# Kernel tuning notes

Hardware: AMD Instinct MI355X
Metric: run time of the kernel (lower is better)

The kernel has to match this reference:

```python
"""Hybrid decoder trunk: DEPTH layers, each
  x += 1/2 * postnorm(SwiGLU(prenorm(x)))            (macaron half-step FFN #1)
  x +=       postnorm(HybridMix(prenorm(x)))         (parallel head-group token mixing)
  x += 1/2 * postnorm(SwiGLU(prenorm(x)))            (macaron half-step FFN #2)
HybridMix: one combined input projection whose columns are partitioned among four
parallel head groups (each GROUP_W = D_MODEL/4 wide, 4 heads/channel-groups of 64):
  A  short gated conv:   B * conv3(C * h)
  B  chunked gMLP spatial gating: u * (tril(W_s) v + b) over 128-position chunks
  C  RWKV-7 time mixing (data-dependent decay, vector-valued in-context learning rate)
  D  Conformer conv module: GLU -> depthwise conv31 -> LayerNorm -> swish
Group outputs are concatenated and sent through one output projection.
Input x: (BATCH, SEQ, D_MODEL) float32. Output: (BATCH, SEQ, D_MODEL).
All mixers are causal (position t reads positions <= t).
"""
import jax, jax.numpy as jnp
from jax import lax

D_MODEL = 1024
BATCH = 8
SEQ = 2048
DEPTH = 2

N_MIXERS = 4
GROUP_W = D_MODEL // N_MIXERS
HEAD_DIM = 64
N_HEADS = GROUP_W // HEAD_DIM
D_FF = 2816
FFN_RESID = 0.5
SC_WIDTH = 3
CHUNK = 128
CM_WIDTH = 31
RANK_W = 32
RANK_A = 32
RANK_G = 64
A_COLS = 3 * GROUP_W
B_COLS = 2 * GROUP_W
C_COLS = 3 * GROUP_W + RANK_W + RANK_A + RANK_G
D_COLS = 2 * GROUP_W
IN_COLS = A_COLS + B_COLS + C_COLS + D_COLS
RMS_EPS = 1e-6
LN_EPS = 1e-5
GN_EPS = 1e-5 * HEAD_DIM


def rms_norm(x, g):
    xf = x.astype(jnp.float32)
    y = xf * lax.rsqrt(jnp.mean(xf * xf, axis=-1, keepdims=True) + RMS_EPS)
    return (y * g.astype(jnp.float32)).astype(x.dtype)


def layer_norm(x, g, b, eps=LN_EPS):
    xf = x.astype(jnp.float32)
    mu = jnp.mean(xf, axis=-1, keepdims=True)
    var = jnp.mean(jnp.square(xf - mu), axis=-1, keepdims=True)
    y = (xf - mu) * lax.rsqrt(var + eps) * g.astype(jnp.float32) + b.astype(jnp.float32)
    return y.astype(x.dtype)


def swiglu(h, w_gate, w_up, w_down):
    return (jax.nn.silu(h @ w_gate) * (h @ w_up)) @ w_down


def token_shift(t):
    return jnp.pad(t, ((0, 0), (1, 0), (0, 0)))[:, :-1, :]


def causal_depthwise_conv(x, w):
    K, C = w.shape
    return lax.conv_general_dilated(
        x, w[:, None, :].astype(x.dtype), window_strides=(1,), padding=[(K - 1, 0)],
        dimension_numbers=("NWC", "WIO", "NWC"), feature_group_count=C)


def spatial_gating(u, v, w_s, b_s, ln_w, ln_b):
    Bsz, S, G = v.shape
    v = layer_norm(v, ln_w, ln_b)
    v = v.reshape(Bsz, S // CHUNK, CHUNK, N_HEADS, G // N_HEADS)
    w = w_s * jnp.tril(jnp.ones((CHUNK, CHUNK), w_s.dtype))
    s = jnp.einsum("hts,bnshd->bnthd", w, v) + b_s.T[None, None, :, :, None]
    return u * s.reshape(Bsz, S, G)


def rwkv7_recurrence(r, w, k, v, a, b):
    Bsz, S, H, N = r.shape
    seq = tuple(jnp.swapaxes(t.astype(jnp.float32), 0, 1) for t in (r, w, k, v, a, b))

    def step(state, inp):
        r_t, w_t, k_t, v_t, a_t, b_t = inp
        sa = jnp.einsum("bhij,bhj->bhi", state, a_t)
        state = (state * w_t[:, :, None, :] + sa[..., None] * b_t[:, :, None, :]
                 + v_t[..., None] * k_t[:, :, None, :])
        y = jnp.einsum("bhij,bhj->bhi", state, r_t)
        return state, y

    s0 = jnp.zeros((Bsz, H, N, N), jnp.float32)
    _, ys = lax.scan(step, s0, seq)
    return jnp.swapaxes(ys, 0, 1)


def rwkv7_time_mix(pc, mu, w0, w_up, a0, a_up, g_up, k_k, k_a, r_k, ln_w, ln_b):
    Bsz, S, _ = pc.shape
    pc = pc + (token_shift(pc) - pc) * mu
    G = GROUP_W
    r, k, v, wd, ad, gd = jnp.split(
        pc, [G, 2 * G, 3 * G, 3 * G + RANK_W, 3 * G + RANK_W + RANK_A], axis=-1)
    w_log = -jax.nn.softplus(-(w0 + jnp.tanh(wd) @ w_up)) - 0.5
    decay = jnp.exp(-jnp.exp(w_log.astype(jnp.float32)))
    a = jax.nn.sigmoid(a0 + ad @ a_up)
    g = jax.nn.sigmoid(gd) @ g_up
    heads = lambda t: t.reshape(Bsz, S, N_HEADS, HEAD_DIM)
    kk = heads(k * k_k).astype(jnp.float32)
    kk = kk / jnp.maximum(jnp.sqrt(jnp.sum(kk * kk, axis=-1, keepdims=True)), 1e-12)
    k = k * (1.0 + (a - 1.0) * k_a)
    rh, kh, vh, ah = heads(r), heads(k), heads(v), heads(a)
    o = rwkv7_recurrence(rh, heads(decay), kh, vh, -kk, kk * ah).astype(pc.dtype)
    o = layer_norm(o, ln_w.reshape(N_HEADS, HEAD_DIM), ln_b.reshape(N_HEADS, HEAD_DIM), eps=GN_EPS)
    o = o + jnp.sum(rh * kh * r_k, axis=-1, keepdims=True) * vh
    return o.reshape(Bsz, S, G) * g


def hybrid_mix(h, w_in, sc_conv_w, sg_ln_w, sg_ln_b, sg_w, sg_b,
               rk_mu, rk_w0, rk_w_up, rk_a0, rk_a_up, rk_g_up, rk_k_k, rk_k_a, rk_r_k,
               rk_ln_w, rk_ln_b, cm_conv_w, cm_conv_b, cm_ln_w, cm_ln_b, w_out):
    p = h @ w_in
    pa, pb, pc, pd = jnp.split(p, [A_COLS, A_COLS + B_COLS, A_COLS + B_COLS + C_COLS], axis=-1)
    gate_b, gate_c, xa = jnp.split(pa, 3, axis=-1)
    y_a = gate_b * causal_depthwise_conv(gate_c * xa, sc_conv_w)
    u, v = jnp.split(pb, 2, axis=-1)
    y_b = spatial_gating(u, v, sg_w, sg_b, sg_ln_w, sg_ln_b)
    y_c = rwkv7_time_mix(pc, rk_mu, rk_w0, rk_w_up, rk_a0, rk_a_up, rk_g_up,
                         rk_k_k, rk_k_a, rk_r_k, rk_ln_w, rk_ln_b)
    z1, z2 = jnp.split(pd, 2, axis=-1)
    zd = causal_depthwise_conv(z1 * jax.nn.sigmoid(z2), cm_conv_w) + cm_conv_b
    y_d = jax.nn.silu(layer_norm(zd, cm_ln_w, cm_ln_b))
    return jnp.concatenate([y_a, y_b, y_c, y_d], axis=-1) @ w_out


def setup_inputs(seed: int = 0) -> dict:
    key = jax.random.key(seed)
    ks = iter(jax.random.split(key, 48))
    nrm = lambda shape, scale: jax.random.normal(next(ks), shape, jnp.float32) * scale
    gain = lambda shape: 1.0 + 0.02 * jax.random.normal(next(ks), shape, jnp.float32)
    L, D, F, G = DEPTH, D_MODEL, D_FF, GROUP_W
    return {
        "x": nrm((BATCH, SEQ, D), 1.0),
        "ffn1_pre_g": gain((L, D)),
        "ffn1_w_gate": nrm((L, D, F), D ** -0.5),
        "ffn1_w_up": nrm((L, D, F), D ** -0.5),
        "ffn1_w_down": nrm((L, F, D), F ** -0.5),
        "ffn1_post_g": gain((L, D)),
        "mix_pre_g": gain((L, D)),
        "w_in": nrm((L, D, IN_COLS), D ** -0.5),
        "sc_conv_w": nrm((L, SC_WIDTH, G), SC_WIDTH ** -0.5),
        "sg_ln_w": gain((L, G)),
        "sg_ln_b": nrm((L, G), 0.02),
        "sg_w": nrm((L, N_HEADS, CHUNK, CHUNK), 0.5 * CHUNK ** -0.5),
        "sg_b": gain((L, N_HEADS, CHUNK)) + nrm((L, N_HEADS, CHUNK), 0.1),
        "rk_mu": jax.random.uniform(next(ks), (L, C_COLS), jnp.float32, 0.0, 1.0),
        "rk_w0": jax.random.uniform(next(ks), (L, G), jnp.float32, -6.0, 1.0),
        "rk_w_up": nrm((L, RANK_W, G), 0.1 * RANK_W ** -0.5),
        "rk_a0": nrm((L, G), 0.1),
        "rk_a_up": nrm((L, RANK_A, G), 0.1 * RANK_A ** -0.5),
        "rk_g_up": nrm((L, RANK_G, G), RANK_G ** -0.5),
        "rk_k_k": 0.85 + nrm((L, G), 0.02),
        "rk_k_a": gain((L, G)),
        "rk_r_k": nrm((L, N_HEADS, HEAD_DIM), 0.1),
        "rk_ln_w": gain((L, G)),
        "rk_ln_b": nrm((L, G), 0.02),
        "cm_conv_w": nrm((L, CM_WIDTH, G), CM_WIDTH ** -0.5),
        "cm_conv_b": nrm((L, G), 0.02),
        "cm_ln_w": gain((L, G)),
        "cm_ln_b": nrm((L, G), 0.02),
        "w_out": nrm((L, D, D), D ** -0.5),
        "mix_post_g": gain((L, D)),
        "ffn2_pre_g": gain((L, D)),
        "ffn2_w_gate": nrm((L, D, F), D ** -0.5),
        "ffn2_w_up": nrm((L, D, F), D ** -0.5),
        "ffn2_w_down": nrm((L, F, D), F ** -0.5),
        "ffn2_post_g": gain((L, D)),
    }


def reference(x, ffn1_pre_g, ffn1_w_gate, ffn1_w_up, ffn1_w_down, ffn1_post_g,
              mix_pre_g, w_in, sc_conv_w, sg_ln_w, sg_ln_b, sg_w, sg_b,
              rk_mu, rk_w0, rk_w_up, rk_a0, rk_a_up, rk_g_up, rk_k_k, rk_k_a, rk_r_k,
              rk_ln_w, rk_ln_b, cm_conv_w, cm_conv_b, cm_ln_w, cm_ln_b, w_out, mix_post_g,
              ffn2_pre_g, ffn2_w_gate, ffn2_w_up, ffn2_w_down, ffn2_post_g):
    for l in range(DEPTH):
        h = rms_norm(x, ffn1_pre_g[l])
        x = x + FFN_RESID * rms_norm(
            swiglu(h, ffn1_w_gate[l], ffn1_w_up[l], ffn1_w_down[l]), ffn1_post_g[l])
        h = rms_norm(x, mix_pre_g[l])
        m = hybrid_mix(h, w_in[l], sc_conv_w[l], sg_ln_w[l], sg_ln_b[l], sg_w[l], sg_b[l],
                       rk_mu[l], rk_w0[l], rk_w_up[l], rk_a0[l], rk_a_up[l], rk_g_up[l],
                       rk_k_k[l], rk_k_a[l], rk_r_k[l], rk_ln_w[l], rk_ln_b[l],
                       cm_conv_w[l], cm_conv_b[l], cm_ln_w[l], cm_ln_b[l], w_out[l])
        x = x + rms_norm(m, mix_post_g[l])
        h = rms_norm(x, ffn2_pre_g[l])
        x = x + FFN_RESID * rms_norm(
            swiglu(h, ffn2_w_gate[l], ffn2_w_up[l], ffn2_w_down[l]), ffn2_post_g[l])
    return x
```

## Files before the change

### kernel.hip

```cpp
#include <hip/hip_runtime.h>
#include <cstdio>
#include <cstdint>

#ifndef DBG_NO_PREP
#define DBG_NO_PREP 0
#endif
#ifndef DBG_NO_D
#define DBG_NO_D 0
#endif
#ifndef DBG_NO_B
#define DBG_NO_B 0
#endif
#ifndef DBG_NO_SCAN
#define DBG_NO_SCAN 0
#endif
#ifndef DBG_NO_GEMM
#define DBG_NO_GEMM 0
#endif
#ifndef MK_ONE_LAUNCH
#define MK_ONE_LAUNCH 1
#endif

namespace pg8 {
#define PG8_LAS __attribute__((address_space(3)))
typedef unsigned short bf16_t;
typedef short bf16x8 __attribute__((ext_vector_type(8)));
typedef float f32x4 __attribute__((ext_vector_type(4)));
typedef unsigned u32x4 __attribute__((ext_vector_type(4)));
constexpr int BM = 256, BK = 64, HALF = 128, HTB = HALF * BK * 2, STAGE_BYTES = 8 * HTB, NXCD = 8, WGM = 8;

__host__ __device__ __forceinline__ int lds_byte(int r, int c) { const int st = (r >> 4) * 2 + (c >> 5), rr = r & 15, cc = c & 31, ob = rr * 64 + cc * 2; return st * 1024 + (ob ^ (((ob >> 9) & 1) << 5)); }
__host__ __device__ __forceinline__ void stage_rc(int b, int& R, int& C) { const int st = b / 1024, sb = b % 1024, swz = sb ^ (((sb >> 9) & 1) << 5); R = (st >> 1) * 16 + swz / 64; C = (st & 1) * 32 + (swz % 64) / 2; }
__host__ __device__ __forceinline__ int perm32(int rho) { const int n = rho >> 4, i = rho & 15; return 8 * (i >> 2) + 4 * n + (i & 3); }

struct Unit { int pm, pn; };
struct Gemm { const bf16_t* A; const bf16_t* Bt; int M, N, K; };

struct StaticOrder {
    int nM, nN, nwg, G, c;
    __host__ __device__ void init(int M, int N, int G_, int c_) { nM = M / BM; nN = N / BM; nwg = nM * nN; G = G_; c = c_; }
    __host__ __device__ bool next(int i, Unit& u) const {
        const long L = (long)i * G + c; if (L >= nwg) return false;
        int wgid = (int)L; { const int q = nwg / NXCD, r = nwg % NXCD, xcd = wgid % NXCD, off = wgid / NXCD; wgid = (xcd < r ? xcd * (q + 1) : r * (q + 1) + (xcd - r) * q) + off; }
        const int nig = WGM * nN, gid = wgid / nig, fm = gid * WGM, gsz = (nM - fm) < WGM ? (nM - fm) : WGM;
        u.pm = fm + ((wgid % nig) % gsz); u.pn = (wgid % nig) / gsz; return true;
    }
    __device__ __forceinline__ void a_ready(const Unit&) const {}
    __device__ __forceinline__ void done(const Unit&) const {}
};

__device__ __forceinline__ unsigned cvt_pk_bf16(float lo, float hi) { unsigned r; asm volatile("v_cvt_pk_bf16_f32 %0, %1, %2" : "=v"(r) : "v"(lo), "v"(hi)); return r; }

struct EpiBf16 {
    static constexpr bool PERM = true, AFTER_DRAIN = false;
    bf16_t* O; int ldc;
    __device__ __forceinline__ void operator()(const f32x4 (&acc)[2][2][4][2], const Unit& u, int wr, int wc, int fr, int fq) const {
        const int row0 = u.pm * BM + wr * 64 + fr; const int col0 = u.pn * BM + wc * 32 + 8 * fq;
#pragma unroll
        for (int ai = 0; ai < 2; ++ai)
#pragma unroll
            for (int m = 0; m < 4; ++m) { bf16_t* rowp = O + (size_t)(row0 + ai * HALF + m * 16) * ldc + col0;
#pragma unroll
                for (int bj = 0; bj < 2; ++bj) { const f32x4 v0 = acc[ai][bj][m][0], v1 = acc[ai][bj][m][1];
                    u32x4 w; w.x = cvt_pk_bf16(v0[0], v0[1]); w.y = cvt_pk_bf16(v0[2], v0[3]); w.z = cvt_pk_bf16(v1[0], v1[1]); w.w = cvt_pk_bf16(v1[2], v1[3]);
                    *(u32x4*)(rowp + bj * HALF) = w; } }
    }
};
__device__ __forceinline__ float silu_f(float x) { return x * __builtin_amdgcn_rcpf(1.0f + __expf(-x)); }
struct EpiSwiGLU {
    static constexpr bool PERM = true, AFTER_DRAIN = false;
    bf16_t* O; int ldc;
    __device__ __forceinline__ void operator()(const f32x4 (&acc)[2][2][4][2], const Unit& u, int wr, int wc, int fr, int fq) const {
        const int row0 = u.pm * BM + wr * 64 + fr; const int col0 = u.pn * HALF + wc * 32 + 8 * fq;
#pragma unroll
        for (int ai = 0; ai < 2; ++ai)
#pragma unroll
            for (int m = 0; m < 4; ++m) { bf16_t* rowp = O + (size_t)(row0 + ai * HALF + m * 16) * ldc + col0;
                const f32x4 g0 = acc[ai][0][m][0], g1 = acc[ai][0][m][1], u0 = acc[ai][1][m][0], u1 = acc[ai][1][m][1];
                float h[8];
#pragma unroll
                for (int e = 0; e < 4; ++e) { h[e] = silu_f(g0[e]) * u0[e]; h[4 + e] = silu_f(g1[e]) * u1[e]; }
                u32x4 w; w.x = cvt_pk_bf16(h[0], h[1]); w.y = cvt_pk_bf16(h[2], h[3]); w.z = cvt_pk_bf16(h[4], h[5]); w.w = cvt_pk_bf16(h[6], h[7]);
                *(u32x4*)rowp = w; }
    }
};

template <class Epi, class Sched, bool ALIGN_EPI = false, bool SP2 = false>
__device__ __forceinline__ void gemm_phase(PG8_LAS unsigned char* lds, const Gemm g, const Sched& S, const Epi& E, const int tid) {
    const int wid = __builtin_amdgcn_readfirstlane(tid >> 6), lane = tid & 63, wr = wid >> 2, wc = wid & 3, fr = lane & 15, fq = lane >> 4;
    const int K = g.K, nt = K / BK;
    unsigned voffA[2], voffB[2];
#pragma unroll
    for (int i = 0; i < 2; ++i) { int R, C; stage_rc(tid * 16 + i * 8192, R, C); const int Rb = Epi::PERM ? ((R & ~31) + perm32(R & 31)) : R;
        voffA[i] = (unsigned)(R * K + C) * 2u; voffB[i] = (unsigned)(Rb * K + C) * 2u; }
    const size_t kstep = (size_t)(BK * 2);
    const size_t hstep = (size_t)HALF * K * 2;
    const size_t tstep = 2 * hstep;
    const unsigned ldsw = (unsigned)wid * 1024u;
    const int aoff = lds_byte(wr * 64 + fr, fq * 8), boff = lds_byte(wc * 32 + fr, fq * 8);
#define PG8_SA(b, h) (((b) * 2 + (h)) * HTB)
#define PG8_SB(b, h) ((4 + (b) * 2 + (h)) * HTB)
#define PG8_STAGE(bufoff, gbase, voff) do { _Pragma("unroll") for (int _i = 0; _i < 2; ++_i) \
        __builtin_amdgcn_global_load_lds((const unsigned*)((const char*)(gbase) + (voff)[_i]), (PG8_LAS unsigned*)(lds + (bufoff) + ldsw + _i * 8192), 16, 0, 0); } while (0)
#define PG8_LDA(dst, b, h) do { _Pragma("unroll") for (int m = 0; m < 4; ++m) _Pragma("unroll") for (int k = 0; k < 2; ++k) dst[m][k] = *(const PG8_LAS bf16x8*)(lds + PG8_SA(b, h) + aoff + m * 2048 + k * 1024); } while (0)
#define PG8_LDB(dst, b, h) do { _Pragma("unroll") for (int n = 0; n < 2; ++n) _Pragma("unroll") for (int k = 0; k < 2; ++k) dst[n][k] = *(const PG8_LAS bf16x8*)(lds + PG8_SB(b, h) + boff + n * 2048 + k * 1024); } while (0)
#define PG8_MMA(ai, bj, At, Bt) do { __builtin_amdgcn_s_setprio(1); _Pragma("unroll") for (int m = 0; m < 4; ++m) _Pragma("unroll") for (int n = 0; n < 2; ++n) _Pragma("unroll") for (int k = 0; k < 2; ++k) \
        acc[ai][bj][m][n] = __builtin_amdgcn_mfma_f32_16x16x32_bf16(Bt[n][k], At[m][k], acc[ai][bj][m][n], 0, 0, 0); __builtin_amdgcn_s_setprio(0); } while (0)
#define PG8_WAIT_V(n) asm volatile("s_waitcnt vmcnt(" #n ")" ::: "memory")
#define PG8_WAIT_L(n) asm volatile("s_waitcnt lgkmcnt(" #n ")" ::: "memory")
#define PG8_BAR __builtin_amdgcn_s_barrier()
#define PG8_SCHED __builtin_amdgcn_sched_barrier(0)
    Unit cur, nxt; int ui = 0;
    if (!S.next(0, cur)) return;
    f32x4 acc[2][2][4][2];
#pragma unroll
    for (int a = 0; a < 2; ++a)
#pragma unroll
        for (int b = 0; b < 2; ++b)
#pragma unroll
            for (int m = 0; m < 4; ++m)
#pragma unroll
                for (int n = 0; n < 2; ++n) acc[a][b][m][n] = (f32x4){0.f, 0.f, 0.f, 0.f};
    bf16x8 At[4][2], B0[2][2], B1[2][2];
    const char* cA = (const char*)g.A + (size_t)cur.pm * tstep; const char* cB = (const char*)g.Bt + (size_t)cur.pn * tstep;
    S.a_ready(cur);
    if constexpr (SP2) {
        PG8_STAGE(PG8_SB(0, 0), cB, voffB); PG8_STAGE(PG8_SB(0, 1), cB + hstep, voffB); PG8_STAGE(PG8_SA(0, 0), cA, voffA); PG8_STAGE(PG8_SA(0, 1), cA + hstep, voffA);
        if (wr == 1) PG8_BAR;
        PG8_WAIT_V(2); PG8_BAR;
        PG8_STAGE(PG8_SB(1, 0), cB + kstep, voffB); PG8_STAGE(PG8_SA(1, 0), cA + kstep, voffA); PG8_STAGE(PG8_SB(1, 1), cB + hstep + kstep, voffB);
        PG8_WAIT_V(6); PG8_BAR;
    } else {
        PG8_STAGE(PG8_SB(0, 0), cB, voffB); PG8_STAGE(PG8_SA(0, 0), cA, voffA); PG8_STAGE(PG8_SB(0, 1), cB + hstep, voffB); PG8_STAGE(PG8_SA(0, 1), cA + hstep, voffA);
        if (wr == 1) PG8_BAR;
        PG8_WAIT_V(4); PG8_BAR;
        PG8_STAGE(PG8_SB(1, 0), cB + kstep, voffB); PG8_STAGE(PG8_SA(1, 0), cA + kstep, voffA); PG8_STAGE(PG8_SB(1, 1), cB + hstep + kstep, voffB);
        PG8_WAIT_V(6); PG8_BAR;
    }
    for (;;) {
        const bool has_next = S.next(ui + 1, nxt);
        const char* nA = has_next ? (const char*)g.A + (size_t)nxt.pm * tstep : cA; const char* nB = has_next ? (const char*)g.Bt + (size_t)nxt.pn * tstep : cB;
        for (int t = 0; t < nt; t += 2) {
            const bool last = (t == nt - 2);
            const char* a1 = cA + (size_t)(t + 1) * kstep;
            const char* a2 = last ? nA : cA + (size_t)(t + 2) * kstep; const char* b2 = last ? nB : cB + (size_t)(t + 2) * kstep;
            const char* a3 = a2 + kstep; const char* b3 = b2 + kstep;
            if (last && has_next) S.a_ready(nxt);
            if constexpr (SP2) {
            PG8_LDB(B0, 0, 0); PG8_LDB(B1, 0, 1); PG8_SCHED; PG8_LDA(At, 0, 0); PG8_STAGE(PG8_SA(1, 1), a1 + hstep, voffA);
            PG8_WAIT_V(8); PG8_WAIT_L(0); PG8_BAR; PG8_MMA(0, 0, At, B0); PG8_MMA(0, 1, At, B1); PG8_BAR; PG8_SCHED;
            PG8_LDA(At, 0, 1); PG8_STAGE(PG8_SB(0, 0), b2, voffB); PG8_STAGE(PG8_SB(0, 1), b2 + hstep, voffB); PG8_STAGE(PG8_SA(0, 0), a2, voffA);
            PG8_WAIT_V(8); PG8_WAIT_L(0); PG8_BAR; PG8_MMA(1, 0, At, B0); PG8_MMA(1, 1, At, B1); PG8_BAR; PG8_SCHED;
            PG8_LDB(B0, 1, 0); PG8_LDB(B1, 1, 1); PG8_SCHED; PG8_LDA(At, 1, 0); PG8_STAGE(PG8_SA(0, 1), a2 + hstep, voffA);
            PG8_WAIT_V(8); PG8_WAIT_L(0); PG8_BAR; PG8_MMA(0, 0, At, B0); PG8_MMA(0, 1, At, B1); PG8_BAR; PG8_SCHED;
            PG8_LDA(At, 1, 1); PG8_STAGE(PG8_SB(1, 0), b3, voffB); PG8_STAGE(PG8_SB(1, 1), b3 + hstep, voffB); PG8_STAGE(PG8_SA(1, 0), a3, voffA);
            PG8_WAIT_V(8); PG8_WAIT_L(0); PG8_BAR; PG8_MMA(1, 0, At, B0); PG8_MMA(1, 1, At, B1); PG8_BAR; PG8_SCHED;
            } else {
            PG8_LDB(B0, 0, 0); PG8_SCHED; PG8_LDA(At, 0, 0); PG8_STAGE(PG8_SA(1, 1), a1 + hstep, voffA);
            PG8_WAIT_L(8); PG8_BAR; PG8_WAIT_L(0); PG8_MMA(0, 0, At, B0); PG8_BAR; PG8_SCHED;
            PG8_LDB(B1, 0, 1); PG8_STAGE(PG8_SB(0, 0), b2, voffB);
            PG8_BAR; PG8_WAIT_L(0); PG8_MMA(0, 1, At, B1); PG8_BAR;
            PG8_LDA(At, 0, 1); PG8_STAGE(PG8_SA(0, 0), a2, voffA);
            PG8_BAR; PG8_WAIT_L(0); PG8_MMA(1, 0, At, B0); PG8_BAR; PG8_SCHED;
            PG8_STAGE(PG8_SB(0, 1), b2 + hstep, voffB);
            PG8_WAIT_V(6); PG8_BAR; PG8_MMA(1, 1, At, B1); PG8_BAR;
            PG8_LDB(B0, 1, 0); PG8_SCHED; PG8_LDA(At, 1, 0); PG8_STAGE(PG8_SA(0, 1), a2 + hstep, voffA);
            PG8_WAIT_L(8); PG8_BAR; PG8_WAIT_L(0); PG8_MMA(0, 0, At, B0); PG8_BAR; PG8_SCHED;
            PG8_LDB(B1, 1, 1); PG8_STAGE(PG8_SB(1, 0), b3, voffB);
            PG8_BAR; PG8_WAIT_L(0); PG8_MMA(0, 1, At, B1); PG8_BAR;
            PG8_LDA(At, 1, 1); PG8_STAGE(PG8_SA(1, 0), a3, voffA);
            PG8_BAR; PG8_WAIT_L(0); PG8_MMA(1, 0, At, B0); PG8_BAR; PG8_SCHED;
            PG8_STAGE(PG8_SB(1, 1), b3 + hstep, voffB);
            PG8_WAIT_V(6); PG8_BAR; PG8_MMA(1, 1, At, B1); PG8_BAR;
            }
        }
        if constexpr (ALIGN_EPI) { if (wr == 0) PG8_BAR; }
        if constexpr (!Epi::AFTER_DRAIN) { E(acc, cur, wr, wc, fr, fq); S.done(cur); }
        if (!has_next) break;
#pragma unroll
        for (int a = 0; a < 2; ++a)
#pragma unroll
            for (int b = 0; b < 2; ++b)
#pragma unroll
                for (int m = 0; m < 4; ++m)
#pragma unroll
                    for (int n = 0; n < 2; ++n) acc[a][b][m][n] = (f32x4){0.f, 0.f, 0.f, 0.f};
        cur = nxt; cA = nA; cB = nB; ++ui;
        if constexpr (ALIGN_EPI) { if (wr == 1) PG8_BAR; }
    }
    PG8_WAIT_V(0);
    if constexpr (!ALIGN_EPI) { if (wr == 0) PG8_BAR; }
    PG8_BAR;
#undef PG8_SA
#undef PG8_SB
#undef PG8_STAGE
#undef PG8_LDA
#undef PG8_LDB
#undef PG8_MMA
#undef PG8_WAIT_V
#undef PG8_WAIT_L
#undef PG8_BAR
#undef PG8_SCHED
}
}

constexpr int NWAVES = 8;
constexpr int BATCH = 8, SEQ = 2048, DM = 1024, M = BATCH * SEQ, DFF = 2816, DEPTH = 2;
constexpr int GW = 256, NH = 4, HD = 64;
constexpr int INC = 2688, INP = 2816;
constexpr int CA = 0, CB = 768, CC = 1280, CD = 2176;
constexpr float RMS_EPS = 1e-6f, LN_EPS = 1e-5f, GN_EPS = 1e-5f * 64.f;

enum { I_X = 0, I_F1PRE, I_F1G, I_F1U, I_F1D, I_F1POST, I_MIXPRE, I_WIN, I_SCW, I_SGLNW, I_SGLNB, I_SGW, I_SGB, I_MU, I_W0, I_WUP, I_A0, I_AUP, I_GUP, I_KK, I_KA, I_RK,
       I_RLNW, I_RLNB, I_CMW, I_CMB, I_CMLNW, I_CMLNB, I_WOUT, I_MIXPOST, I_F2PRE, I_F2G, I_F2U, I_F2D, I_F2POST, N_IN };

constexpr size_t MiB = 1u << 20;
constexpr size_t WS_CTL = 0, CTL_ZERO_BYTES = 1 * MiB;
constexpr size_t WS_WGU1 = 1 * MiB;
constexpr size_t WS_WD1 = 12 * MiB;
constexpr size_t WS_WIN = WS_WD1 + 5 * MiB + MiB / 2;
constexpr size_t WS_WOUT = 23 * MiB;
constexpr size_t WS_WGU2 = 25 * MiB;
constexpr size_t WS_WD2 = 36 * MiB;
constexpr size_t WS_PH = 42 * MiB;
constexpr size_t WS_HB = 130 * MiB;
constexpr size_t WS_Y = 162 * MiB;
constexpr size_t WS_G = WS_Y, WS_V = WS_Y + 8 * MiB, WS_BONUS = WS_Y + 16 * MiB;
constexpr size_t WS_REC = 194 * MiB;
constexpr size_t WS_GY = 219 * MiB;
constexpr size_t WS_HYV = 227 * MiB;
constexpr size_t WS_ST0 = 243 * MiB;
constexpr size_t WS_END = 251 * MiB;
constexpr int CW_BAR = 4096;

constexpr int RING_BYTES = 131072;
constexpr int LDSCTL_OFF = 145408, MISC_OFF = LDSCTL_OFF + 320;
constexpr int LDS_BYTES = 147456;

#define GAS __attribute__((address_space(1)))
#define LAS __attribute__((address_space(3)))
typedef unsigned short bf16;
typedef unsigned v4u __attribute__((ext_vector_type(4)));
typedef unsigned v2u __attribute__((ext_vector_type(2)));
typedef float f32x4 __attribute__((ext_vector_type(4)));
typedef float f32x16 __attribute__((ext_vector_type(16)));
typedef short bf16x8 __attribute__((ext_vector_type(8)));
typedef GAS unsigned gu32;
#define LDS_WAIT() asm volatile("s_waitcnt lgkmcnt(0)" ::: "memory")
#define VM_WAIT() asm volatile("s_waitcnt vmcnt(0)" ::: "memory")
__device__ __forceinline__ unsigned f2bf(float f) { unsigned u = __builtin_bit_cast(unsigned, f); return (u + 0x7fffu + ((u >> 16) & 1u)) >> 16; }
__device__ __forceinline__ unsigned pk2(float lo, float hi) { return f2bf(lo) | (f2bf(hi) << 16); }
__device__ __forceinline__ float bf2f(unsigned h) { return __builtin_bit_cast(float, h << 16); }
__device__ __forceinline__ float bflo(unsigned w) { return __builtin_bit_cast(float, w << 16); }
__device__ __forceinline__ float bfhi(unsigned w) { return __builtin_bit_cast(float, w & 0xffff0000u); }
__device__ __forceinline__ float sigmoid_f(float x) { return __builtin_amdgcn_rcpf(1.0f + __expf(-x)); }

#define XB_TMO      128
#define XB_XCNT(j)  (256  + 64 * (j))
#define XB_XSUB(j)  (1280 + 64 * (j))
#define XB_XGEN(j)  (2304 + 64 * (j))
#define XB_TOP      3328
#define XB_TOPGEN   3392
#define XCD_BAR_WORDS 3456
#define XB_SPIN_CAP (1u << 20)
__device__ __forceinline__ unsigned xb_ld(unsigned* p)              { return __hip_atomic_load(p, __ATOMIC_RELAXED, __HIP_MEMORY_SCOPE_AGENT); }
__device__ __forceinline__ unsigned xb_add(unsigned* p, unsigned v) { return __hip_atomic_fetch_add(p, v, __ATOMIC_RELAXED, __HIP_MEMORY_SCOPE_AGENT); }
__device__ __forceinline__ unsigned xb_xcc_id() { return (unsigned)__builtin_amdgcn_s_getreg((3 << 11) | 20) & 0xFu; }
#define XB_SPIN(cond, bar) do { unsigned _sp = 0; while (cond) { __builtin_amdgcn_s_sleep(1); \
    if ((++_sp & 255u) == 0u) { if (xb_ld(&(bar)[XB_TMO])) break; if (_sp > XB_SPIN_CAP) { atomicAdd(&(bar)[XB_TMO], 1u); break; } } } } while (0)
struct XcdBarrier { unsigned* bar; unsigned x; volatile LAS unsigned* st; };
__device__ __forceinline__ XcdBarrier xcd_barrier_post(unsigned* bar, volatile LAS unsigned* st) {
    XcdBarrier b; b.bar = bar; b.x = xb_xcc_id(); b.st = st;
    if (threadIdx.x == 0) (void)xb_add(&bar[XB_XCNT(b.x)], 1u);
    return b;
}
__device__ __forceinline__ void xcd_barrier_complete(unsigned* bar, unsigned x, unsigned& nloc, unsigned& nx) {
    const unsigned G = gridDim.x * gridDim.y * gridDim.z;
    unsigned sum, cnt, mine, sp = 0u;
    for (;;) {
        sum = 0u; cnt = 0u; mine = 0u;
#pragma unroll
        for (unsigned j = 0; j < 16; ++j) { const unsigned c = xb_ld(&bar[XB_XCNT(j)]); sum += c; cnt += (c > 0u) ? 1u : 0u; mine = (j == x) ? c : mine; }
        if (sum == G) break;
        __builtin_amdgcn_s_sleep(1);
        if ((++sp & 255u) == 0u) { if (xb_ld(&bar[XB_TMO])) break; if (sp > XB_SPIN_CAP) { atomicAdd(&bar[XB_TMO], 1u); break; } }
    }
    nloc = mine > 0u ? mine : 1u; nx = cnt > 0u ? cnt : 1u;
}
__device__ __forceinline__ void xcd_barrier(const XcdBarrier& b) {
    asm volatile("s_waitcnt vmcnt(0)" ::: "memory");
    __syncthreads();
    if (threadIdx.x == 0) {
        unsigned* bar = b.bar;
        __builtin_amdgcn_s_waitcnt(0);
        unsigned nloc = b.st[0], nx = b.st[1];
        if (nloc == 0u) { xcd_barrier_complete(bar, b.x, nloc, nx); b.st[0] = nloc; b.st[1] = nx; }
        const unsigned old = xb_add(&bar[XB_XSUB(b.x)], 1u);
        const unsigned gen = old / nloc;
        if (old + 1u == (gen + 1u) * nloc) {
            __builtin_amdgcn_fence(__ATOMIC_RELEASE, "agent");
            asm volatile("s_waitcnt vmcnt(0)" ::: "memory");
            const unsigned og = xb_add(&bar[XB_TOP], 1u);
            const unsigned tg = og / nx;
            if (og + 1u == (tg + 1u) * nx) xb_add(&bar[XB_TOPGEN], 1u);
            else XB_SPIN(xb_ld(&bar[XB_TOPGEN]) == tg, bar);
            __builtin_amdgcn_fence(__ATOMIC_ACQUIRE, "agent");
            xb_add(&bar[XB_XGEN(b.x)], 1u);
            asm volatile("s_waitcnt vmcnt(0)" ::: "memory");
        } else {
            XB_SPIN(xb_ld(&bar[XB_XGEN(b.x)]) == gen, bar);
            __builtin_amdgcn_fence(__ATOMIC_ACQUIRE, "agent");
            asm volatile("s_waitcnt vmcnt(0)" ::: "memory");
        }
    }
    __syncthreads();
}

__device__ __forceinline__ float wave_sum(float v) {
#pragma unroll
    for (int o = 1; o < 64; o <<= 1) v += __shfl_xor(v, o);
    return v;
}
__device__ __forceinline__ float sum8(float v) {
    v += __builtin_bit_cast(float, __builtin_amdgcn_update_dpp(0, __builtin_bit_cast(int, v), 0xB1, 0xf, 0xf, true));
    v += __builtin_bit_cast(float, __builtin_amdgcn_update_dpp(0, __builtin_bit_cast(int, v), 0x4E, 0xf, 0xf, true));
    v += __builtin_bit_cast(float, __builtin_amdgcn_update_dpp(0, __builtin_bit_cast(int, v), 0x141, 0xf, 0xf, true));
    return v;
}

struct Ctx {
    LAS unsigned char* lds;
    int tid, lane, wave, vcu, G;
    const float* const* in;
};

__device__ __forceinline__ void transpose_item(const float* W, int K, int N, bf16* WT, int row_off, LAS float* scr, int item, int lane) {
    const int nblk = N / 32, kb = item / nblk, nb = item % nblk, k0 = 64 * kb, n0 = 32 * nb;
#pragma unroll 8
    for (int i = 0; i < 32; ++i) { const int kk = 2 * i + (lane >> 5); scr[kk * 33 + (lane & 31)] = W[(size_t)(k0 + kk) * N + n0 + (lane & 31)]; }
    LDS_WAIT(); asm volatile("" ::: "memory");
    const int c = lane & 7;
#pragma unroll
    for (int j = 0; j < 4; ++j) { const int n = (lane >> 3) + 8 * j; const LAS float* s = scr + (8 * c) * 33 + n;
        v4u o; o.x = pk2(s[0 * 33], s[1 * 33]); o.y = pk2(s[2 * 33], s[3 * 33]); o.z = pk2(s[4 * 33], s[5 * 33]); o.w = pk2(s[6 * 33], s[7 * 33]);
        *(v4u*)(WT + (size_t)(row_off + n0 + n) * K + k0 + 8 * c) = o; }
    LDS_WAIT(); asm volatile("" ::: "memory");
}
__device__ __forceinline__ void transpose_item_gu(const float* W, bf16* WT, int up, LAS float* scr, int item, int lane) {
    const int nblk = DFF / 32, nb = item % nblk, n0 = 32 * nb;
    const int dest0 = (n0 / 128) * 256 + (n0 % 128) + up * 128;
    transpose_item(W, DM, DFF, WT, dest0 - n0, scr, item, lane);
}

struct Args { const float* in[N_IN]; float* out; unsigned char* ws; int ph_lo, ph_hi; };

__device__ __forceinline__ void convert_weights(const Args& a, int l, LAS unsigned char* lds, int gw, int NGW, int wave, int lane) {
    LAS float* scr = (LAS float*)(lds + wave * 16384);
    constexpr int I_GU = (DM / 64) * (DFF / 32), I_DN = (DFF / 64) * (DM / 32), I_IN = (DM / 64) * (INC / 32), I_OUT = (DM / 64) * (DM / 32);
    constexpr int NITEMS = 4 * I_GU + 2 * I_DN + I_IN + I_OUT;
    unsigned char* ws = a.ws;
    const size_t oGU = (size_t)l * DM * DFF, oIN = (size_t)l * DM * INC, oOUT = (size_t)l * DM * DM;
    for (int it = gw; it < NITEMS; it += NGW) {
        int r = it;
        if (r < I_GU) { transpose_item_gu(a.in[I_F1G] + oGU, (bf16*)(ws + WS_WGU1), 0, scr, r, lane); continue; } r -= I_GU;
        if (r < I_GU) { transpose_item_gu(a.in[I_F1U] + oGU, (bf16*)(ws + WS_WGU1), 1, scr, r, lane); continue; } r -= I_GU;
        if (r < I_GU) { transpose_item_gu(a.in[I_F2G] + oGU, (bf16*)(ws + WS_WGU2), 0, scr, r, lane); continue; } r -= I_GU;
        if (r < I_GU) { transpose_item_gu(a.in[I_F2U] + oGU, (bf16*)(ws + WS_WGU2), 1, scr, r, lane); continue; } r -= I_GU;
        if (r < I_DN) { transpose_item(a.in[I_F1D] + oGU, DFF, DM, (bf16*)(ws + WS_WD1), 0, scr, r, lane); continue; } r -= I_DN;
        if (r < I_DN) { transpose_item(a.in[I_F2D] + oGU, DFF, DM, (bf16*)(ws + WS_WD2), 0, scr, r, lane); continue; } r -= I_DN;
        if (r < I_IN) { transpose_item(a.in[I_WIN] + oIN, DM, INC, (bf16*)(ws + WS_WIN), 0, scr, r, lane); continue; } r -= I_IN;
        transpose_item(a.in[I_WOUT] + oOUT, DM, DM, (bf16*)(ws + WS_WOUT), 0, scr, r, lane);
    }
    { v4u* z = (v4u*)((bf16*)(ws + WS_WIN) + (size_t)INC * DM); const int n16 = (INP - INC) * DM * 2 / 16;
      for (int i = gw * 64 + lane; i < n16; i += NGW * 64) z[i] = (v4u){0u, 0u, 0u, 0u}; }
}

__device__ __forceinline__ void row_phase(const float* xsrc, float* xdst, const bf16* y, const float* gpost, float scale, const float* gnext, bf16* hb, int gw, int NGW, int lane) {
    for (int m = gw; m < M; m += NGW) {
        const f32x4* xr = (const f32x4*)(xsrc + (size_t)m * DM) + lane;
        f32x4 v[4];
#pragma unroll
        for (int j = 0; j < 4; ++j) v[j] = xr[64 * j];
        if (y) {
            const v2u* yr = (const v2u*)(y + (size_t)m * DM) + lane; f32x4 yv[4]; float s = 0.f;
#pragma unroll
            for (int j = 0; j < 4; ++j) { const v2u w = yr[64 * j]; yv[j] = (f32x4){bflo(w.x), bfhi(w.x), bflo(w.y), bfhi(w.y)}; s += (yv[j].x * yv[j].x + yv[j].y * yv[j].y) + (yv[j].z * yv[j].z + yv[j].w * yv[j].w); }
            const float rs = scale * __builtin_amdgcn_rsqf(wave_sum(s) * (1.f / DM) + RMS_EPS);
#pragma unroll
            for (int j = 0; j < 4; ++j) { const f32x4 g = ((const f32x4*)gpost)[64 * j + lane]; v[j] = v[j] + (yv[j] * rs) * g; }
        }
        if (y || xsrc != xdst) { f32x4* xo = (f32x4*)(xdst + (size_t)m * DM) + lane;
#pragma unroll
            for (int j = 0; j < 4; ++j) xo[64 * j] = v[j]; }
        if (gnext) {
            float s2 = 0.f;
#pragma unroll
            for (int j = 0; j < 4; ++j) s2 += (v[j].x * v[j].x + v[j].y * v[j].y) + (v[j].z * v[j].z + v[j].w * v[j].w);
            const float rs2 = __builtin_amdgcn_rsqf(wave_sum(s2) * (1.f / DM) + RMS_EPS);
            v2u* ho = (v2u*)(hb + (size_t)m * DM) + lane;
#pragma unroll
            for (int j = 0; j < 4; ++j) { const f32x4 g = ((const f32x4*)gnext)[64 * j + lane]; const f32x4 h = (v[j] * rs2) * g; v2u w; w.x = pk2(h.x, h.y); w.y = pk2(h.z, h.w); ho[64 * j] = w; }
        }
    }
}

__device__ __forceinline__ void mixA_unit(const bf16* P, const float* scw, bf16* ycat, int unit, int tid) {
    const int b = unit >> 5, t0 = (unit & 31) * 64;
    const int cp = tid & 127, tg = tid >> 7, c = 2 * cp;
    const float w0a = scw[c], w0b = scw[c + 1], w1a = scw[GW + c], w1b = scw[GW + c + 1], w2a = scw[2 * GW + c], w2b = scw[2 * GW + c + 1];
    const int ts = t0 + tg * 16;
    float g2a = 0.f, g2b = 0.f, g1a = 0.f, g1b = 0.f;
    const bf16* prow = P + (size_t)(b * SEQ) * INP;
    if (ts >= 2) { const unsigned gc = *(const unsigned*)(prow + (size_t)(ts - 2) * INP + CA + 256 + c), xa = *(const unsigned*)(prow + (size_t)(ts - 2) * INP + CA + 512 + c); g2a = bflo(gc) * bflo(xa); g2b = bfhi(gc) * bfhi(xa); }
    if (ts >= 1) { const unsigned gc = *(const unsigned*)(prow + (size_t)(ts - 1) * INP + CA + 256 + c), xa = *(const unsigned*)(prow + (size_t)(ts - 1) * INP + CA + 512 + c); g1a = bflo(gc) * bflo(xa); g1b = bfhi(gc) * bfhi(xa); }
#pragma unroll 4
    for (int i = 0; i < 16; ++i) {
        const bf16* pr = prow + (size_t)(ts + i) * INP + CA;
        const unsigned gb = *(const unsigned*)(pr + c), gc = *(const unsigned*)(pr + 256 + c), xa = *(const unsigned*)(pr + 512 + c);
        const float g0a = bflo(gc) * bflo(xa), g0b = bfhi(gc) * bfhi(xa);
        const float ya = bflo(gb) * (w0a * g2a + w1a * g1a + w2a * g0a), yb = bfhi(gb) * (w0b * g2b + w1b * g1b + w2b * g0b);
        *(unsigned*)(ycat + (size_t)(b * SEQ + ts + i) * DM + c) = pk2(ya, yb);
        g2a = g1a; g2b = g1b; g1a = g0a; g1b = g0b;
    }
}

__device__ __forceinline__ void mixD_unit(const bf16* P, const float* cw, const float* cb, const float* lnw, const float* lnb, bf16* ycat, LAS unsigned char* lds, int unit, int tid, int wave, int lane) {
    const int b = unit >> 5, t0 = (unit & 31) * 64;
    LAS float* L = (LAS float*)lds;
    const bf16* prow = P + (size_t)(b * SEQ) * INP + CD;
    for (int idx = tid; idx < 94 * 128; idx += 512) {
        const int s = idx >> 7, cp = idx & 127, tok = t0 - 30 + s; float ga = 0.f, gb = 0.f;
        if (tok >= 0) { const unsigned z1 = *(const unsigned*)(prow + (size_t)tok * INP + 2 * cp), z2 = *(const unsigned*)(prow + (size_t)tok * INP + 256 + 2 * cp);
            ga = bflo(z1) * sigmoid_f(bflo(z2)); gb = bfhi(z1) * sigmoid_f(bfhi(z2)); }
        L[s * 256 + 2 * cp] = ga; L[s * 256 + 2 * cp + 1] = gb;
    }
    __syncthreads();
    const int c = tid & 255, tg = tid >> 8;
    float w[31];
#pragma unroll
    for (int j = 0; j < 31; ++j) w[j] = cw[j * GW + c];
    const float bias = cb[c];
    float res[32];
#pragma unroll
    for (int ps = 0; ps < 2; ++ps) {
        float acc[16];
#pragma unroll
        for (int i = 0; i < 16; ++i) acc[i] = bias;
#pragma unroll
        for (int s = 0; s < 46; ++s) {
            const float gv = L[(tg * 32 + ps * 16 + s) * 256 + c];
#pragma unroll
            for (int tt = 0; tt < 16; ++tt) { const int j = s - tt; if (j >= 0 && j <= 30) acc[tt] += w[j] * gv; }
        }
#pragma unroll
        for (int i = 0; i < 16; ++i) res[ps * 16 + i] = acc[i];
        asm volatile("" ::: "memory");
    }
    __syncthreads();
#pragma unroll
    for (int tt = 0; tt < 32; ++tt) L[(tg * 32 + tt) * 256 + c] = res[tt];
    __syncthreads();
    const f32x4 gw4 = ((const f32x4*)lnw)[lane], gb4 = ((const f32x4*)lnb)[lane];
#pragma unroll 2
    for (int i = 0; i < 8; ++i) {
        const int tt = wave * 8 + i; const f32x4 z = *(const LAS f32x4*)(L + tt * 256 + 4 * lane);
        const float mean = wave_sum((z.x + z.y) + (z.z + z.w)) * (1.f / 256.f);
        const f32x4 d = z - mean; const float var = wave_sum((d.x * d.x + d.y * d.y) + (d.z * d.z + d.w * d.w)) * (1.f / 256.f);
        const float rstd = __builtin_amdgcn_rsqf(var + LN_EPS);
        f32x4 o = (d * rstd) * gw4 + gb4; o.x = pg8::silu_f(o.x); o.y = pg8::silu_f(o.y); o.z = pg8::silu_f(o.z); o.w = pg8::silu_f(o.w);
        v2u wv; wv.x = pk2(o.x, o.y); wv.y = pk2(o.z, o.w);
        *(v2u*)(ycat + (size_t)(b * SEQ + t0 + tt) * DM + 768 + 4 * lane) = wv;
    }
    __syncthreads();
}

__device__ __forceinline__ void mixB_unit(const bf16* P, const float* lnw, const float* lnb, const float* sgw, const float* sgb, bf16* ycat, LAS unsigned char* lds, int unit, int tid, int wave, int lane) {
    const int b = unit >> 4, n = unit & 15, tok0 = b * SEQ + n * 128;
    LAS bf16* VT = (LAS bf16*)lds;
    {
        const f32x4 gw4 = ((const f32x4*)lnw)[lane], gb4 = ((const f32x4*)lnb)[lane];
#pragma unroll 4
        for (int i = 0; i < 16; ++i) {
            const int s = wave * 16 + i; const v2u w = *(const v2u*)(P + (size_t)(tok0 + s) * INP + CB + 256 + 4 * lane);
            const f32x4 v = (f32x4){bflo(w.x), bfhi(w.x), bflo(w.y), bfhi(w.y)};
            const float mean = wave_sum((v.x + v.y) + (v.z + v.w)) * (1.f / 256.f);
            const f32x4 d = v - mean; const float var = wave_sum((d.x * d.x + d.y * d.y) + (d.z * d.z + d.w * d.w)) * (1.f / 256.f);
            const float rstd = __builtin_amdgcn_rsqf(var + LN_EPS);
            const f32x4 o = (d * rstd) * gw4 + gb4;
            VT[(4 * lane + 0) * 136 + s] = (bf16)f2bf(o.x); VT[(4 * lane + 1) * 136 + s] = (bf16)f2bf(o.y);
            VT[(4 * lane + 2) * 136 + s] = (bf16)f2bf(o.z); VT[(4 * lane + 3) * 136 + s] = (bf16)f2bf(o.w);
        }
    }
    __syncthreads();
    const int h = wave >> 1, rh = wave & 1, r = lane & 31, hh = lane >> 5;
#pragma unroll
    for (int ti = 0; ti < 2; ++ti) {
        const int i = ti == 0 ? rh : 3 - rh;
        f32x16 acc0, acc1;
#pragma unroll
        for (int e = 0; e < 16; ++e) { acc0[e] = 0.f; acc1[e] = 0.f; }
        const int nks = 2 * (i + 1), t = 32 * i + r;
        const float* wrow = sgw + ((size_t)h * 128 + t) * 128;
        for (int ks = 0; ks < nks; ++ks) {
            const int s0 = 16 * ks + 8 * hh;
            const f32x4 wa = *(const f32x4*)(wrow + s0), wb = *(const f32x4*)(wrow + s0 + 4);
            float wv[8] = {wa.x, wa.y, wa.z, wa.w, wb.x, wb.y, wb.z, wb.w};
            bf16x8 A;
#pragma unroll
            for (int e = 0; e < 8; ++e) A[e] = (short)f2bf((s0 + e <= t) ? wv[e] : 0.f);
            const bf16x8 B0 = *(const LAS bf16x8*)(VT + (64 * h + r) * 136 + s0), B1 = *(const LAS bf16x8*)(VT + (64 * h + 32 + r) * 136 + s0);
            acc0 = __builtin_amdgcn_mfma_f32_32x32x16_bf16(A, B0, acc0, 0, 0, 0);
            acc1 = __builtin_amdgcn_mfma_f32_32x32x16_bf16(A, B1, acc1, 0, 0, 0);
        }
#pragma unroll
        for (int reg = 0; reg < 16; ++reg) {
            const int row = (reg & 3) + 8 * (reg >> 2) + 4 * hh, tt = 32 * i + row; const size_t tok = (size_t)(tok0 + tt);
            const float bias = sgb[h * 128 + tt];
            const int c0 = 64 * h + r;
            const float u0 = bf2f(P[tok * INP + CB + c0]), u1 = bf2f(P[tok * INP + CB + c0 + 32]);
            ycat[tok * DM + 256 + c0] = (bf16)f2bf(u0 * (acc0[reg] + bias));
            ycat[tok * DM + 256 + c0 + 32] = (bf16)f2bf(u1 * (acc1[reg] + bias));
        }
    }
    __syncthreads();
}

struct RwkvW { const float *mu, *w0, *wup, *a0, *aup, *gup, *kk, *ka, *rk; };
constexpr int XS = 72, NPS = 68;
constexpr int X_AT = 0, X_RT = 9216, X_BT = 18432, X_KT = 27648, X_VT = 36864, X_BH = 46080, X_KH = 55296, X_NP = 64512, X_NK = 81920, X_MB = 91136, X_MK = 100352, X_X2 = 109568,
              X_L = 126976, X_TOT = 143360, X_END = 145408;
constexpr int X_ZT = X_BT;
constexpr int REC_BYTES = 25600;

__device__ __forceinline__ f32x16 mm64(const LAS bf16* PA, const LAS bf16* PB, int r, int hh, f32x16 acc) {
#pragma unroll
    for (int ks = 0; ks < 4; ++ks) {
        const bf16x8 av = *(const LAS bf16x8*)(PA + r * XS + 16 * ks + 8 * hh), bv = *(const LAS bf16x8*)(PB + r * XS + 16 * ks + 8 * hh);
        acc = __builtin_amdgcn_mfma_f32_32x32x16_bf16(av, bv, acc, 0, 0, 0);
    }
    return acc;
}
__device__ __forceinline__ float quad_sum(float v) {
    v += __builtin_bit_cast(float, __builtin_amdgcn_update_dpp(0, __builtin_bit_cast(int, v), 0xB1, 0xf, 0xf, true));
    v += __builtin_bit_cast(float, __builtin_amdgcn_update_dpp(0, __builtin_bit_cast(int, v), 0x4E, 0xf, 0xf, true));
    return v;
}
__device__ __forceinline__ float sx(short v) { return __builtin_bit_cast(float, (unsigned)(unsigned short)v << 16); }
#define WG_BAR() do { asm volatile("s_waitcnt vmcnt(0) lgkmcnt(0)" ::: "memory"); __builtin_amdgcn_s_barrier(); asm volatile("" ::: "memory"); } while (0)

__device__ __forceinline__ void rwkv_chunk_unit(const bf16* P, const RwkvW& W, unsigned char* ws, LAS unsigned char* lds, int unit, int tid, int wave, int lane) {
    const int b = unit >> 5, cidx = unit & 31, t0 = cidx * 64;
    const bf16* prow = P + (size_t)(b * SEQ) * INP + CC;
    LAS bf16* Lb = (LAS bf16*)(lds + X_L);
    for (int idx = tid; idx < 64 * 128; idx += 512) {
        const int tt = idx >> 7, j = idx & 127, tok = t0 + tt;
        const float cur = bf2f(prow[(size_t)tok * INP + 768 + j]); const float prev = tok > 0 ? bf2f(prow[(size_t)(tok - 1) * INP + 768 + j]) : 0.f;
        const float xs = cur + (prev - cur) * W.mu[768 + j];
        float o; if (j < 32) o = tanhf(xs); else if (j < 64) o = xs; else o = sigmoid_f(xs);
        Lb[tt * 128 + j] = (bf16)f2bf(o);
    }
    __syncthreads();
    const int tg = wave;
    LAS bf16* PAt = (LAS bf16*)(lds + X_AT); LAS bf16* PRt = (LAS bf16*)(lds + X_RT); LAS bf16* PBt = (LAS bf16*)(lds + X_BT); LAS bf16* PKt = (LAS bf16*)(lds + X_KT);
    LAS bf16* PVT = (LAS bf16*)(lds + X_VT); LAS bf16* PBH = (LAS bf16*)(lds + X_BH); LAS bf16* PKH = (LAS bf16*)(lds + X_KH);
    LAS float* PNP = (LAS float*)(lds + X_NP); LAS bf16* PNK = (LAS bf16*)(lds + X_NK); LAS bf16* PMB = (LAS bf16*)(lds + X_MB); LAS bf16* PMK = (LAS bf16*)(lds + X_MK);
    LAS float* PX2 = (LAS float*)(lds + X_X2); LAS float* PTOT = (LAS float*)(lds + X_TOT); LAS bf16* PZT = (LAS bf16*)(lds + X_ZT);
    bf16* Vg = (bf16*)(ws + WS_V); bf16* Gg = (bf16*)(ws + WS_G); float* Bon = (float*)(ws + WS_BONUS);
#pragma nounroll
    for (int h = 0; h < NH; ++h) {
        int tidh = tid; asm volatile("" : "+v"(tidh));
        const int c = tidh & 63, r = tidh & 31, hh = (tidh >> 5) & 1;
        const int ch = 64 * h + c;
        const size_t rc = (size_t)((b * NH + h) * 32 + cidx);
        unsigned char* rec = ws + WS_REC + rc * REC_BYTES;
        const size_t tokb = (size_t)(b * SEQ + t0 + 8 * tg);
        float lw8[8];
        {
            float wup[32];
#pragma unroll
            for (int j = 0; j < 32; ++j) wup[j] = W.wup[j * GW + ch];
            const float w0 = W.w0[ch];
#pragma unroll
            for (int i = 0; i < 8; ++i) {
                const LAS bf16x8* Lr = (const LAS bf16x8*)(Lb + (8 * tg + i) * 128);
                float z0 = w0, z1 = 0.f;
#pragma unroll
                for (int q = 0; q < 4; q += 2) { const bf16x8 x = Lr[q], y = Lr[q + 1];
#pragma unroll
                    for (int e = 0; e < 8; ++e) { z0 += sx(x[e]) * wup[8 * q + e]; z1 += sx(y[e]) * wup[8 * q + 8 + e]; } }
                const float nz = -(z0 + z1); const float sp = fmaxf(nz, 0.f) + log1pf(__expf(-fabsf(nz)));
                lw8[i] = -__expf(-sp - 0.5f);
                asm volatile("" ::: "memory");
            }
        }
        float lc[8]; { float run = 0.f;
#pragma unroll
            for (int i = 0; i < 8; ++i) { run += lw8[i]; lc[i] = run; } }
        PTOT[tg * 64 + c] = lc[7];
        WG_BAR();
        float off = 0.f, ltot = 0.f;
#pragma unroll
        for (int g = 0; g < 8; ++g) { const float tv = PTOT[g * 64 + c]; ltot += tv; off += (g < tg) ? tv : 0.f; }
        if (tg == 0) ((float*)(rec + 24576))[c] = __expf(ltot);
        {
            float gup[64];
#pragma unroll
            for (int j = 0; j < 64; ++j) gup[j] = W.gup[j * GW + ch];
#pragma unroll
            for (int i = 0; i < 8; ++i) {
                const LAS bf16x8* Lr = (const LAS bf16x8*)(Lb + (8 * tg + i) * 128 + 64);
                float g0 = 0.f, g1 = 0.f;
#pragma unroll
                for (int q = 0; q < 8; q += 2) { const bf16x8 x = Lr[q], y = Lr[q + 1];
#pragma unroll
                    for (int e = 0; e < 8; ++e) { g0 += sx(x[e]) * gup[8 * q + e]; g1 += sx(y[e]) * gup[8 * q + 8 + e]; } }
                Gg[(tokb + i) * GW + ch] = (bf16)f2bf(g0 + g1);
                asm volatile("" ::: "memory");
            }
        }
        {
            float aup[32];
#pragma unroll
            for (int j = 0; j < 32; ++j) aup[j] = W.aup[j * GW + ch];
            const float mur = W.mu[ch], muk = W.mu[256 + ch], muv = W.mu[512 + ch], a0 = W.a0[ch], kkc = W.kk[ch], kac = W.ka[ch], rkc = W.rk[ch];
            const int ts = t0 + 8 * tg;
            float pr = 0.f, pk = 0.f, pv = 0.f;
            if (ts > 0) { const bf16* q = prow + (size_t)(ts - 1) * INP; pr = bf2f(q[ch]); pk = bf2f(q[256 + ch]); pv = bf2f(q[512 + ch]); }
#pragma unroll
            for (int i = 0; i < 8; ++i) {
                const bf16* q = prow + (size_t)(ts + i) * INP;
                const float cr = bf2f(q[ch]), ck = bf2f(q[256 + ch]), cv = bf2f(q[512 + ch]);
                const float rr = cr + (pr - cr) * mur, k = ck + (pk - ck) * muk, v = cv + (pv - cv) * muv;
                pr = cr; pk = ck; pv = cv;
                const LAS bf16x8* Lr = (const LAS bf16x8*)(Lb + (8 * tg + i) * 128 + 32);
                float z0 = a0, z1 = 0.f;
#pragma unroll
                for (int q2 = 0; q2 < 4; q2 += 2) { const bf16x8 x = Lr[q2], y = Lr[q2 + 1];
#pragma unroll
                    for (int e = 0; e < 8; ++e) { z0 += sx(x[e]) * aup[8 * q2 + e]; z1 += sx(y[e]) * aup[8 * q2 + 8 + e]; } }
                const float asig = sigmoid_f(z0 + z1);
                float kk = k * kkc; const float nrm = sqrtf(wave_sum(kk * kk)); kk = kk / fmaxf(nrm, 1e-12f);
                const float k2 = k * (1.f + (asig - 1.f) * kac);
                const float bon = wave_sum(rr * k2 * rkc);
                const float rq = bf2f(f2bf(rr)), kq = bf2f(f2bf(k2)), kkq = bf2f(f2bf(kk)), bq = bf2f(f2bf(kk * asig));
                const unsigned vq = f2bf(v);
                Vg[(tokb + i) * GW + ch] = (bf16)vq;
                if ((tidh & 63) == 0) Bon[(tokb + i) * NH + h] = bon;
                const int t = 8 * tg + i; const float Lt = off + lc[i], Lm = Lt - lw8[i];
                const float eL = __expf(Lt), eLm = __expf(Lm), enL = __expf(-Lt), eCL = __expf(ltot - Lt);
                PAt[t * XS + c] = (bf16)f2bf(-kkq * eLm); PRt[t * XS + c] = (bf16)f2bf(rq * eL); PBt[t * XS + c] = (bf16)f2bf(bq * enL); PKt[t * XS + c] = (bf16)f2bf(kq * enL);
                PVT[c * XS + t] = (bf16)vq; PBH[c * XS + t] = (bf16)f2bf(bq * eCL); PKH[c * XS + t] = (bf16)f2bf(kq * eCL);
                asm volatile("" ::: "memory");
            }
        }
        WG_BAR();
        {
            const int prod = wave >> 1, nt = wave & 1, t = 32 * nt + r;
            const LAS bf16* PA = (prod & 1) ? PKt : PBt; const LAS bf16* PB = (prod >> 1) ? PRt : PAt;
#pragma unroll
            for (int mt = 0; mt < 2; ++mt) {
                f32x16 acc;
#pragma unroll
                for (int e = 0; e < 16; ++e) acc[e] = 0.f;
                if (mt <= nt) acc = mm64(PA + 32 * mt * XS, PB + 32 * nt * XS, r, hh, acc);
#pragma unroll
                for (int g = 0; g < 4; ++g) {
                    const int tau0 = 32 * mt + 8 * g + 4 * hh; float vv[4];
#pragma unroll
                    for (int e = 0; e < 4; ++e) { const int tau = tau0 + e; const bool keep = (prod >= 2) ? (tau <= t) : (tau < t); vv[e] = keep ? acc[4 * g + e] : 0.f; }
                    if (prod == 0) {
#pragma unroll
                        for (int e = 0; e < 4; ++e) PNP[t * NPS + e * 16 + (8 * mt + 2 * g + hh)] = vv[e];
                    } else {
                        LAS bf16* PD = (prod == 1) ? PNK : (prod == 2) ? PMB : PMK;
                        v2u w; w.x = pk2(vv[0], vv[1]); w.y = pk2(vv[2], vv[3]); *(LAS v2u*)(PD + t * XS + tau0) = w;
                    }
                }
            }
        }
        WG_BAR();
        if (wave < 4) {
            const int mt = wave >> 1, nt = wave & 1, t = 32 * nt + r;
            f32x16 acc;
#pragma unroll
            for (int e = 0; e < 16; ++e) acc[e] = 0.f;
            acc = mm64(PVT + 32 * mt * XS, PNK + 32 * nt * XS, r, hh, acc);
#pragma unroll
            for (int g = 0; g < 4; ++g) *(LAS f32x4*)(PX2 + t * NPS + 32 * mt + 8 * g + 4 * hh) = (f32x4){acc[4 * g], acc[4 * g + 1], acc[4 * g + 2], acc[4 * g + 3]};
        }
        WG_BAR();
        {
            const int col = tidh >> 2, s = tidh & 3;
            float xr[16], zr[16];
#pragma unroll
            for (int m = 0; m < 16; ++m) { zr[m] = 0.f; xr[m] = (col < 64) ? bf2f(PAt[(4 * m + s) * XS + col]) : PX2[(4 * m + s) * NPS + (col - 64)]; }
#pragma unroll
            for (int t = 0; t < 64; ++t) {
                const int nm = (t + 3) >> 2;
                float p0 = (s == (t & 3)) ? xr[t >> 2] : 0.f, p1 = 0.f;
#pragma unroll
                for (int m4 = 0; m4 < (nm + 3) / 4; ++m4) {
                    const f32x4 nv = *(const LAS f32x4*)(PNP + t * NPS + s * 16 + 4 * m4);
                    p0 += nv.x * zr[4 * m4]; if (4 * m4 + 1 < nm) p1 += nv.y * zr[4 * m4 + 1]; if (4 * m4 + 2 < nm) p0 += nv.z * zr[4 * m4 + 2]; if (4 * m4 + 3 < nm) p1 += nv.w * zr[4 * m4 + 3];
                }
                const float tot = quad_sum(p0 + p1);
                zr[t >> 2] = (s == (t & 3)) ? tot : zr[t >> 2];
            }
#pragma unroll
            for (int m = 0; m < 16; ++m) PZT[col * XS + 4 * m + s] = (bf16)f2bf(zr[m]);
        }
        WG_BAR();
        {
            const int tl = wave & 3, mt = tl >> 1, nt = tl & 1;
            f32x16 acc;
#pragma unroll
            for (int e = 0; e < 16; ++e) acc[e] = 0.f;
            if (wave < 4) {
                acc = mm64(PZT + (64 + 32 * mt) * XS, PMB + 32 * nt * XS, r, hh, acc);
                acc = mm64(PVT + 32 * mt * XS, PMK + 32 * nt * XS, r, hh, acc);
                float* hy = (float*)(ws + WS_HYV) + rc * 4096;
#pragma unroll
                for (int g = 0; g < 4; ++g) *(f32x4*)(hy + ((tl * 4 + g) * 64 + (tidh & 63)) * 4) = (f32x4){acc[4 * g], acc[4 * g + 1], acc[4 * g + 2], acc[4 * g + 3]};
#pragma unroll
                for (int e = 0; e < 16; ++e) acc[e] = 0.f;
                acc = mm64(PZT + 32 * mt * XS, PMB + 32 * nt * XS, r, hh, acc);
                bf16* gy = (bf16*)(ws + WS_GY) + rc * 4096; const int t = 32 * nt + r;
#pragma unroll
                for (int g = 0; g < 4; ++g) { const int j0 = 32 * mt + 8 * g + 4 * hh; const v2u rv = *(const LAS v2u*)(PRt + t * XS + j0);
                    v2u w; w.x = pk2(acc[4 * g] + bflo(rv.x), acc[4 * g + 1] + bfhi(rv.x)); w.y = pk2(acc[4 * g + 2] + bflo(rv.y), acc[4 * g + 3] + bfhi(rv.y)); *(v2u*)(gy + t * 64 + j0) = w; }
            } else {
                acc = mm64(PBH + 32 * mt * XS, PZT + (64 + 32 * nt) * XS, r, hh, acc);
                acc = mm64(PKH + 32 * mt * XS, PVT + 32 * nt * XS, r, hh, acc);
#pragma unroll
                for (int g = 0; g < 4; ++g) *(f32x4*)(rec + 8192 + ((tl * 4 + g) * 64 + (tidh & 63)) * 16) = (f32x4){acc[4 * g], acc[4 * g + 1], acc[4 * g + 2], acc[4 * g + 3]};
#pragma unroll
                for (int e = 0; e < 16; ++e) acc[e] = 0.f;
                acc = mm64(PZT + 32 * mt * XS, PBH + 32 * nt * XS, r, hh, acc);
#pragma unroll
                for (int g = 0; g < 4; ++g) { const int f = (nt * 2 + mt) * 2 + (g >> 1);
                    v2u w; w.x = pk2(acc[4 * g], acc[4 * g + 1]); w.y = pk2(acc[4 * g + 2], acc[4 * g + 3]); *(v2u*)(rec + f * 1024 + (tidh & 63) * 16 + (g & 1) * 8) = w; }
            }
        }
        WG_BAR();
    }
}

__device__ __forceinline__ void dma_record(const unsigned char* g, LAS unsigned char* slot, int lane) {
#pragma unroll
    for (int k = 0; k < REC_BYTES / 1024; ++k) __builtin_amdgcn_global_load_lds((const unsigned*)(g + k * 1024 + lane * 16), (LAS unsigned*)(slot + k * 1024), 16, 0, 0);
}
__device__ __forceinline__ void rwkv_scan_unit(unsigned char* ws, LAS unsigned char* lds, int bh, int wave, int lane) {
    const unsigned char* recs = ws + WS_REC + (size_t)bh * 32 * REC_BYTES;
    bf16* st0 = (bf16*)(ws + WS_ST0) + (size_t)bh * 32 * 4096;
    const int r = lane & 31, hh = lane >> 5;
    if (wave >= 1 && wave <= 5) dma_record(recs + (size_t)(wave - 1) * REC_BYTES, lds + (wave - 1) * REC_BYTES, lane);
    f32x16 S[2][2];
#pragma unroll
    for (int a = 0; a < 2; ++a)
#pragma unroll
        for (int b2 = 0; b2 < 2; ++b2)
#pragma unroll
            for (int e = 0; e < 16; ++e) S[a][b2][e] = 0.f;
#pragma nounroll
    for (int c = 0; c < 32; ++c) {
        const int sl = c % 5;
        if (wave == 1 + sl) asm volatile("s_waitcnt vmcnt(0)" ::: "memory");
        asm volatile("s_waitcnt lgkmcnt(0)" ::: "memory"); __builtin_amdgcn_s_barrier(); asm volatile("" ::: "memory");
        if (wave == 0) {
            const LAS unsigned char* slot = lds + sl * REC_BYTES;
            bf16* so = st0 + (size_t)c * 4096;
            bf16x8 Bf[2][2][2];
#pragma unroll
            for (int jt = 0; jt < 2; ++jt)
#pragma unroll
                for (int ct = 0; ct < 2; ++ct) {
#pragma unroll
                    for (int g = 0; g < 4; ++g) { v2u w; w.x = pk2(S[jt][ct][4 * g], S[jt][ct][4 * g + 1]); w.y = pk2(S[jt][ct][4 * g + 2], S[jt][ct][4 * g + 3]);
                        *(v2u*)(so + (32 * ct + r) * 64 + 32 * jt + 8 * g + 4 * hh) = w;
                        Bf[jt][ct][g >> 1][4 * (g & 1) + 0] = (short)(w.x & 0xffff); Bf[jt][ct][g >> 1][4 * (g & 1) + 1] = (short)(w.x >> 16);
                        Bf[jt][ct][g >> 1][4 * (g & 1) + 2] = (short)(w.y & 0xffff); Bf[jt][ct][g >> 1][4 * (g & 1) + 3] = (short)(w.y >> 16); }
                }
            f32x16 Sn[2][2];
#pragma unroll
            for (int jo = 0; jo < 2; ++jo) {
                f32x4 wc[4];
#pragma unroll
                for (int g = 0; g < 4; ++g) wc[g] = *(const LAS f32x4*)(slot + 24576 + (32 * jo + 8 * g + 4 * hh) * 4);
#pragma unroll
                for (int ct = 0; ct < 2; ++ct) {
                    f32x16 acc;
#pragma unroll
                    for (int g = 0; g < 4; ++g) { const f32x4 nv = *(const LAS f32x4*)(slot + 8192 + (((jo * 2 + ct) * 4 + g) * 64 + lane) * 16);
#pragma unroll
                        for (int e = 0; e < 4; ++e) acc[4 * g + e] = nv[e] + wc[g][e] * S[jo][ct][4 * g + e]; }
#pragma unroll
                    for (int jt = 0; jt < 2; ++jt)
#pragma unroll
                        for (int s2 = 0; s2 < 2; ++s2) { const bf16x8 av = *(const LAS bf16x8*)(slot + ((jo * 2 + jt) * 2 + s2) * 1024 + lane * 16);
                            acc = __builtin_amdgcn_mfma_f32_32x32x16_bf16(av, Bf[jt][ct][s2], acc, 0, 0, 0); }
                    Sn[jo][ct] = acc;
                }
            }
#pragma unroll
            for (int a = 0; a < 2; ++a)
#pragma unroll
                for (int b2 = 0; b2 < 2; ++b2) S[a][b2] = Sn[a][b2];
        } else if (c >= 1 && c + 4 < 32 && wave == 1 + ((c + 4) % 5)) {
            dma_record(recs + (size_t)(c + 4) * REC_BYTES, lds + ((c + 4) % 5) * REC_BYTES, lane);
        }
    }
    asm volatile("s_waitcnt vmcnt(0) lgkmcnt(0)" ::: "memory"); __builtin_amdgcn_s_barrier(); asm volatile("" ::: "memory");
}

__device__ __forceinline__ void rwkv_out_unit(const unsigned char* ws, const float* lnw, const float* lnb, bf16* ycat, int unit, int wave, int lane) {
    const int b = unit >> 5, cidx = unit & 31, h = wave >> 1, nt = wave & 1, r = lane & 31, hh = lane >> 5;
    const size_t rc = (size_t)((b * NH + h) * 32 + cidx);
    const bf16* st0 = (const bf16*)(ws + WS_ST0) + rc * 4096; const bf16* gy = (const bf16*)(ws + WS_GY) + rc * 4096; const float* hy = (const float*)(ws + WS_HYV) + rc * 4096;
    const bf16* Vg = (const bf16*)(ws + WS_V); const bf16* Gg = (const bf16*)(ws + WS_G); const float* Bon = (const float*)(ws + WS_BONUS);
    f32x16 acc[2];
#pragma unroll
    for (int mt = 0; mt < 2; ++mt) {
#pragma unroll
        for (int g = 0; g < 4; ++g) { const f32x4 x = *(const f32x4*)(hy + (((mt * 2 + nt) * 4 + g) * 64 + lane) * 4); acc[mt][4 * g] = x.x; acc[mt][4 * g + 1] = x.y; acc[mt][4 * g + 2] = x.z; acc[mt][4 * g + 3] = x.w; }
#pragma unroll
        for (int ks = 0; ks < 4; ++ks) { const bf16x8 av = *(const bf16x8*)(st0 + (32 * mt + r) * 64 + 16 * ks + 8 * hh), bv = *(const bf16x8*)(gy + (32 * nt + r) * 64 + 16 * ks + 8 * hh);
            acc[mt] = __builtin_amdgcn_mfma_f32_32x32x16_bf16(av, bv, acc[mt], 0, 0, 0); }
    }
    float s1 = 0.f;
#pragma unroll
    for (int mt = 0; mt < 2; ++mt)
#pragma unroll
        for (int e = 0; e < 16; ++e) s1 += acc[mt][e];
    s1 += __shfl_xor(s1, 32);
    const float mean = s1 * (1.f / 64.f); float s2 = 0.f;
#pragma unroll
    for (int mt = 0; mt < 2; ++mt)
#pragma unroll
        for (int e = 0; e < 16; ++e) { const float d = acc[mt][e] - mean; s2 += d * d; }
    s2 += __shfl_xor(s2, 32);
    const float rstd = __builtin_amdgcn_rsqf(s2 * (1.f / 64.f) + GN_EPS);
    const size_t tok = (size_t)(b * SEQ + cidx * 64 + 32 * nt + r);
    const float bon = Bon[tok * NH + h];
#pragma unroll
    for (int mt = 0; mt < 2; ++mt)
#pragma unroll
        for (int g = 0; g < 4; ++g) {
            const int i0 = 64 * h + 32 * mt + 8 * g + 4 * hh;
            const f32x4 gw = *(const f32x4*)(lnw + i0), gb = *(const f32x4*)(lnb + i0);
            const v2u vv = *(const v2u*)(Vg + tok * GW + i0), gg = *(const v2u*)(Gg + tok * GW + i0);
            const float o0 = ((acc[mt][4 * g] - mean) * rstd * gw.x + gb.x + bon * bflo(vv.x)) * bflo(gg.x);
            const float o1 = ((acc[mt][4 * g + 1] - mean) * rstd * gw.y + gb.y + bon * bfhi(vv.x)) * bfhi(gg.x);
            const float o2 = ((acc[mt][4 * g + 2] - mean) * rstd * gw.z + gb.z + bon * bflo(vv.y)) * bflo(gg.y);
            const float o3 = ((acc[mt][4 * g + 3] - mean) * rstd * gw.w + gb.w + bon * bfhi(vv.y)) * bfhi(gg.y);
            v2u w; w.x = pk2(o0, o1); w.y = pk2(o2, o3);
            *(v2u*)(ycat + tok * DM + 512 + i0) = w;
        }
}

constexpr int PH_PER_LAYER = 12, N_PHASES = 1 + DEPTH * PH_PER_LAYER;
__global__ void __launch_bounds__(NWAVES * 64, 2) mega_fwd(Args args) {
    extern __shared__ __attribute__((aligned(16))) unsigned char lds_raw[];
    LAS unsigned char* lds = (LAS unsigned char*)lds_raw;
    const int G = gridDim.x, bx = blockIdx.x;
    const int vcu = (G % 8 == 0) ? (bx % 8) * (G / 8) + bx / 8 : bx;
    const int NGW = G * NWAVES;
    unsigned char* ws = args.ws;
    volatile LAS unsigned* MISC = (volatile LAS unsigned*)(lds + MISC_OFF);
    for (int u = threadIdx.x; u < (LDS_BYTES - LDSCTL_OFF) / 4; u += NWAVES * 64) ((LAS unsigned*)(lds + LDSCTL_OFF))[u] = 0u;
    __syncthreads();
    XcdBarrier bar; bar.bar = (unsigned*)(ws + WS_CTL) + CW_BAR; bar.x = 0; bar.st = nullptr;
    if (MK_ONE_LAUNCH) bar = xcd_barrier_post((unsigned*)(ws + WS_CTL) + CW_BAR, MISC + 8);
    const int lo = args.ph_lo, hi = args.ph_hi;
#define IN(k) (lo <= (k) && (k) < hi)
#define SEAM(k) do { if (MK_ONE_LAUNCH && IN(k) && IN((k) + 1)) xcd_barrier(bar); } while (0)

    float* X = args.out;
    bf16* HB = (bf16*)(ws + WS_HB); bf16* PH = (bf16*)(ws + WS_PH); bf16* Y = (bf16*)(ws + WS_Y); bf16* YCAT = HB;

#pragma nounroll
    for (int p = lo; p < hi; ++p) {
        const int l = (p == 0) ? 0 : (p - 1) / PH_PER_LAYER, k = (p == 0) ? -1 : (p - 1) % PH_PER_LAYER;
        int tid = threadIdx.x; asm volatile("" : "+v"(tid));
        const int lane = tid & 63, wave = __builtin_amdgcn_readfirstlane(tid >> 6), gw = vcu * NWAVES + wave;
        if (k == 0 || k == 9) {
            pg8::Gemm g{HB, (const bf16*)(ws + (k == 0 ? WS_WGU1 : WS_WGU2)), M, 2 * DFF, DM}; pg8::StaticOrder S; S.init(M, 2 * DFF, G, bx); pg8::EpiSwiGLU E{PH, DFF};
            if (!DBG_NO_GEMM) pg8::gemm_phase<pg8::EpiSwiGLU, pg8::StaticOrder, true, true>(lds, g, S, E, tid);
        } else if (k == 1 || k == 3 || k == 7 || k == 10) {
            const bf16* A = (k == 3) ? HB : (k == 7 ? YCAT : PH);
            const size_t wo = (k == 1) ? WS_WD1 : (k == 3) ? WS_WIN : (k == 7) ? WS_WOUT : WS_WD2;
            const int N = (k == 3) ? INP : DM, K = (k == 1 || k == 10) ? DFF : DM;
            pg8::Gemm g{A, (const bf16*)(ws + wo), M, N, K}; pg8::StaticOrder S; S.init(M, N, G, bx); pg8::EpiBf16 E{(k == 3) ? PH : Y, N};
            if (!DBG_NO_GEMM) pg8::gemm_phase<pg8::EpiBf16, pg8::StaticOrder, true, true>(lds, g, S, E, tid);
        } else if (k == -1) {
            convert_weights(args, 0, lds, gw, NGW, wave, lane);
            row_phase(args.in[I_X], X, nullptr, nullptr, 0.f, args.in[I_F1PRE], HB, gw, NGW, lane);
        } else if (k == 2 || k == 8 || k == 11) {
            if (k == 11 && l + 1 < DEPTH) convert_weights(args, l + 1, lds, gw, NGW, wave, lane);
            const float* gpost = (k == 2 ? args.in[I_F1POST] : k == 8 ? args.in[I_MIXPOST] : args.in[I_F2POST]) + l * DM;
            const float* gnext = (k == 2) ? args.in[I_MIXPRE] + l * DM : (k == 8) ? args.in[I_F2PRE] + l * DM : ((l + 1 < DEPTH) ? args.in[I_F1PRE] + (l + 1) * DM : nullptr);
            row_phase(X, X, Y, gpost, k == 8 ? 1.0f : 0.5f, gnext, HB, gw, NGW, lane);
        } else if (k == 4) {
            for (int u = vcu; u < 256 + 256 + 128 + 256; u += G) {
                int ll = l; asm volatile("" : "+s"(ll)); int tid = threadIdx.x; asm volatile("" : "+v"(tid)); const int lane = tid & 63, wave = __builtin_amdgcn_readfirstlane(tid >> 6);
                if (u < 256) {
                    RwkvW RW{args.in[I_MU] + ll * 896, args.in[I_W0] + ll * GW, args.in[I_WUP] + ll * 32 * GW, args.in[I_A0] + ll * GW, args.in[I_AUP] + ll * 32 * GW, args.in[I_GUP] + ll * 64 * GW,
                             args.in[I_KK] + ll * GW, args.in[I_KA] + ll * GW, args.in[I_RK] + ll * GW};
                    if (!DBG_NO_PREP) rwkv_chunk_unit(PH, RW, ws, lds, u, tid, wave, lane); }
                else if (u < 512) { if (!DBG_NO_D) mixD_unit(PH, args.in[I_CMW] + ll * 31 * GW, args.in[I_CMB] + ll * GW, args.in[I_CMLNW] + ll * GW, args.in[I_CMLNB] + ll * GW, YCAT, lds, u - 256, tid, wave, lane); }
                else if (u < 640) { if (!DBG_NO_B) mixB_unit(PH, args.in[I_SGLNW] + ll * GW, args.in[I_SGLNB] + ll * GW, args.in[I_SGW] + (size_t)ll * NH * 128 * 128, args.in[I_SGB] + ll * NH * 128, YCAT, lds, u - 512, tid, wave, lane); }
                else mixA_unit(PH, args.in[I_SCW] + ll * 3 * GW, YCAT, u - 640, tid);
            }
        } else if (k == 5) {
            for (int u = vcu; u < BATCH * NH; u += G) { if (!DBG_NO_SCAN) rwkv_scan_unit(ws, lds, u, wave, lane); }
        } else {
            for (int u = vcu; u < M / 64; u += G) rwkv_out_unit(ws, args.in[I_RLNW] + l * GW, args.in[I_RLNB] + l * GW, YCAT, u, wave, lane);
        }
        if (MK_ONE_LAUNCH && p + 1 < hi) xcd_barrier(bar);
    }
#undef IN
#undef SEAM
}

extern "C" void kernel_launch(void* const* d_in, const int* in_sizes, int n_in, void* d_out, int out_size, void* d_ws, size_t ws_size, hipStream_t stream) {
    static int grid = 0;
    if (grid == 0) {
        if (n_in != N_IN || in_sizes[0] != M * DM || out_size != M * DM || ws_size < WS_END) { fprintf(stderr, "kernel_launch: unexpected shapes (n_in %d, in0 %d, out %d, ws %zu)\n", n_in, n_in > 0 ? in_sizes[0] : -1, out_size, ws_size); grid = -1; return; }
        int dev = 0, cus = 0, per_cu = 0;
        if (hipGetDevice(&dev) != hipSuccess || hipDeviceGetAttribute(&cus, hipDeviceAttributeMultiprocessorCount, dev) != hipSuccess) { grid = -1; return; }
        if (hipFuncSetAttribute((const void*)mega_fwd, hipFuncAttributeMaxDynamicSharedMemorySize, LDS_BYTES) != hipSuccess) { fprintf(stderr, "kernel_launch: hipFuncSetAttribute failed\n"); grid = -1; return; }
        if (hipOccupancyMaxActiveBlocksPerMultiprocessor(&per_cu, (const void*)mega_fwd, NWAVES * 64, LDS_BYTES) != hipSuccess || per_cu < 1) { fprintf(stderr, "kernel_launch: occupancy query says %d blocks per CU\n", per_cu); (void)hipGetLastError(); grid = -1; return; }
        grid = cus;
    }
    if (grid < 0) return;
    (void)hipMemsetAsync((char*)d_ws + WS_CTL, 0, CTL_ZERO_BYTES, stream);
    Args a{};
    for (int i = 0; i < N_IN; ++i) a.in[i] = (const float*)d_in[i];
    a.out = (float*)d_out; a.ws = (unsigned char*)d_ws;
#if MK_ONE_LAUNCH
    a.ph_lo = 0; a.ph_hi = N_PHASES;
    void* kargs[] = {&a};
    hipError_t e = hipLaunchCooperativeKernel((const void*)mega_fwd, dim3(grid), dim3(NWAVES * 64), kargs, LDS_BYTES, stream);
    if (e != hipSuccess) fprintf(stderr, "kernel_launch: cooperative launch failed: %s (grid %d)\n", hipGetErrorString(e), grid);
#else
    for (int p = 0; p < N_PHASES; ++p) { a.ph_lo = p; a.ph_hi = p + 1; hipLaunchKernelGGL(mega_fwd, dim3(grid), dim3(NWAVES * 64), LDS_BYTES, stream, a); }
#endif
}
```

Measured before the change: 2.191 ms.

## Unroll phase dispatch, batch mixer loads, use DPP reductions and native bf16 converts

The runtime phase switch becomes a statically unrolled per-layer sequence that reads kernel arguments from constant address space. The mixer units (A, B, D) now issue all their global loads up front, with vectorised bf16x8 loads in D. The wave reduction moves from shuffles to DPP plus readlane, bf16 packing uses the compiler conversion, and exp uses exp2. WG_BAR no longer waits on vmcnt. REP_* macros are added for repetition experiments; they default to 1.

Result: faster. 1.969 ms (-10.2%).

```diff
diff --git a/kernel.hip b/kernel.hip
--- a/kernel.hip
+++ b/kernel.hip
@@ -16,6 +16,33 @@
 #endif
 #ifndef DBG_NO_GEMM
 #define DBG_NO_GEMM 0
+#endif
+#ifndef REP_GEMM
+#define REP_GEMM 1
+#endif
+#ifndef REP_MIX
+#define REP_MIX 1
+#endif
+#ifndef REP_CH
+#define REP_CH 1
+#endif
+#ifndef REP_D
+#define REP_D 1
+#endif
+#ifndef REP_B
+#define REP_B 1
+#endif
+#ifndef REP_A
+#define REP_A 1
+#endif
+#ifndef REP_X2
+#define REP_X2 1
+#endif
+#ifndef REP_X3
+#define REP_X3 1
+#endif
+#ifndef REP_CONV
+#define REP_CONV 1
 #endif
 #ifndef MK_ONE_LAUNCH
 #define MK_ONE_LAUNCH 1
@@ -40,8 +67,8 @@
     int nM, nN, nwg, G, c;
     __host__ __device__ void init(int M, int N, int G_, int c_) { nM = M / BM; nN = N / BM; nwg = nM * nN; G = G_; c = c_; }
     __host__ __device__ bool next(int i, Unit& u) const {
-        const long L = (long)i * G + c; if (L >= nwg) return false;
-        int wgid = (int)L; { const int q = nwg / NXCD, r = nwg % NXCD, xcd = wgid % NXCD, off = wgid / NXCD; wgid = (xcd < r ? xcd * (q + 1) : r * (q + 1) + (xcd - r) * q) + off; }
+        const int L = i * G + c; if (L >= nwg) return false;
+        int wgid = L; { const int q = nwg / NXCD, r = nwg % NXCD, xcd = wgid % NXCD, off = wgid / NXCD; wgid = (xcd < r ? xcd * (q + 1) : r * (q + 1) + (xcd - r) * q) + off; }
         const int nig = WGM * nN, gid = wgid / nig, fm = gid * WGM, gsz = (nM - fm) < WGM ? (nM - fm) : WGM;
         u.pm = fm + ((wgid % nig) % gsz); u.pn = (wgid % nig) / gsz; return true;
     }
@@ -49,7 +76,8 @@
     __device__ __forceinline__ void done(const Unit&) const {}
 };
 
-__device__ __forceinline__ unsigned cvt_pk_bf16(float lo, float hi) { unsigned r; asm volatile("v_cvt_pk_bf16_f32 %0, %1, %2" : "=v"(r) : "v"(lo), "v"(hi)); return r; }
+typedef __bf16 bf16x2_t __attribute__((ext_vector_type(2))); typedef float f32x2_t __attribute__((ext_vector_type(2)));
+__device__ __forceinline__ unsigned cvt_pk_bf16(float lo, float hi) { return __builtin_bit_cast(unsigned, __builtin_convertvector((f32x2_t){lo, hi}, bf16x2_t)); }
 
 struct EpiBf16 {
     static constexpr bool PERM = true, AFTER_DRAIN = false;
@@ -249,11 +277,13 @@
 #define LDS_WAIT() asm volatile("s_waitcnt lgkmcnt(0)" ::: "memory")
 #define VM_WAIT() asm volatile("s_waitcnt vmcnt(0)" ::: "memory")
 __device__ __forceinline__ unsigned f2bf(float f) { unsigned u = __builtin_bit_cast(unsigned, f); return (u + 0x7fffu + ((u >> 16) & 1u)) >> 16; }
-__device__ __forceinline__ unsigned pk2(float lo, float hi) { return f2bf(lo) | (f2bf(hi) << 16); }
+__device__ __forceinline__ unsigned pk2(float lo, float hi) { return pg8::cvt_pk_bf16(lo, hi); }
 __device__ __forceinline__ float bf2f(unsigned h) { return __builtin_bit_cast(float, h << 16); }
+__device__ __forceinline__ float sx(short v) { return __builtin_bit_cast(float, (unsigned)(unsigned short)v << 16); }
 __device__ __forceinline__ float bflo(unsigned w) { return __builtin_bit_cast(float, w << 16); }
 __device__ __forceinline__ float bfhi(unsigned w) { return __builtin_bit_cast(float, w & 0xffff0000u); }
-__device__ __forceinline__ float sigmoid_f(float x) { return __builtin_amdgcn_rcpf(1.0f + __expf(-x)); }
+__device__ __forceinline__ float fexp(float x) { return __builtin_amdgcn_exp2f(x * 1.4426950408889634f); }
+__device__ __forceinline__ float sigmoid_f(float x) { return __builtin_amdgcn_rcpf(1.0f + fexp(-x)); }
 
 #define XB_TMO      128
 #define XB_XCNT(j)  (256  + 64 * (j))
@@ -317,9 +347,14 @@
 }
 
 __device__ __forceinline__ float wave_sum(float v) {
-#pragma unroll
-    for (int o = 1; o < 64; o <<= 1) v += __shfl_xor(v, o);
-    return v;
+    v += __builtin_bit_cast(float, __builtin_amdgcn_update_dpp(0, __builtin_bit_cast(int, v), 0xB1, 0xf, 0xf, true));
+    v += __builtin_bit_cast(float, __builtin_amdgcn_update_dpp(0, __builtin_bit_cast(int, v), 0x4E, 0xf, 0xf, true));
+    v += __builtin_bit_cast(float, __builtin_amdgcn_update_dpp(0, __builtin_bit_cast(int, v), 0x141, 0xf, 0xf, true));
+    v += __builtin_bit_cast(float, __builtin_amdgcn_update_dpp(0, __builtin_bit_cast(int, v), 0x140, 0xf, 0xf, true));
+    const int iv = __builtin_bit_cast(int, v);
+    const float a = __builtin_bit_cast(float, __builtin_amdgcn_readlane(iv, 0)), b = __builtin_bit_cast(float, __builtin_amdgcn_readlane(iv, 16)),
+                c = __builtin_bit_cast(float, __builtin_amdgcn_readlane(iv, 32)), d = __builtin_bit_cast(float, __builtin_amdgcn_readlane(iv, 48));
+    return (a + b) + (c + d);
 }
 __device__ __forceinline__ float sum8(float v) {
     v += __builtin_bit_cast(float, __builtin_amdgcn_update_dpp(0, __builtin_bit_cast(int, v), 0xB1, 0xf, 0xf, true));
@@ -354,22 +389,23 @@
 
 struct Args { const float* in[N_IN]; float* out; unsigned char* ws; int ph_lo, ph_hi; };
 
-__device__ __forceinline__ void convert_weights(const Args& a, int l, LAS unsigned char* lds, int gw, int NGW, int wave, int lane) {
+#define CAS __attribute__((address_space(4)))
+#define KARG(ka, i) (*(const float* const CAS*)((ka) + 8 * (i)))
+__device__ __forceinline__ void convert_weights(const CAS char* ka, unsigned char* ws, int l, LAS unsigned char* lds, int gw, int NGW, int wave, int lane) {
     LAS float* scr = (LAS float*)(lds + wave * 16384);
     constexpr int I_GU = (DM / 64) * (DFF / 32), I_DN = (DFF / 64) * (DM / 32), I_IN = (DM / 64) * (INC / 32), I_OUT = (DM / 64) * (DM / 32);
     constexpr int NITEMS = 4 * I_GU + 2 * I_DN + I_IN + I_OUT;
-    unsigned char* ws = a.ws;
     const size_t oGU = (size_t)l * DM * DFF, oIN = (size_t)l * DM * INC, oOUT = (size_t)l * DM * DM;
     for (int it = gw; it < NITEMS; it += NGW) {
         int r = it;
-        if (r < I_GU) { transpose_item_gu(a.in[I_F1G] + oGU, (bf16*)(ws + WS_WGU1), 0, scr, r, lane); continue; } r -= I_GU;
-        if (r < I_GU) { transpose_item_gu(a.in[I_F1U] + oGU, (bf16*)(ws + WS_WGU1), 1, scr, r, lane); continue; } r -= I_GU;
-        if (r < I_GU) { transpose_item_gu(a.in[I_F2G] + oGU, (bf16*)(ws + WS_WGU2), 0, scr, r, lane); continue; } r -= I_GU;
-        if (r < I_GU) { transpose_item_gu(a.in[I_F2U] + oGU, (bf16*)(ws + WS_WGU2), 1, scr, r, lane); continue; } r -= I_GU;
-        if (r < I_DN) { transpose_item(a.in[I_F1D] + oGU, DFF, DM, (bf16*)(ws + WS_WD1), 0, scr, r, lane); continue; } r -= I_DN;
-        if (r < I_DN) { transpose_item(a.in[I_F2D] + oGU, DFF, DM, (bf16*)(ws + WS_WD2), 0, scr, r, lane); continue; } r -= I_DN;
-        if (r < I_IN) { transpose_item(a.in[I_WIN] + oIN, DM, INC, (bf16*)(ws + WS_WIN), 0, scr, r, lane); continue; } r -= I_IN;
-        transpose_item(a.in[I_WOUT] + oOUT, DM, DM, (bf16*)(ws + WS_WOUT), 0, scr, r, lane);
+        if (r < I_GU) { transpose_item_gu(KARG(ka, I_F1G) + oGU, (bf16*)(ws + WS_WGU1), 0, scr, r, lane); continue; } r -= I_GU;
+        if (r < I_GU) { transpose_item_gu(KARG(ka, I_F1U) + oGU, (bf16*)(ws + WS_WGU1), 1, scr, r, lane); continue; } r -= I_GU;
+        if (r < I_GU) { transpose_item_gu(KARG(ka, I_F2G) + oGU, (bf16*)(ws + WS_WGU2), 0, scr, r, lane); continue; } r -= I_GU;
+        if (r < I_GU) { transpose_item_gu(KARG(ka, I_F2U) + oGU, (bf16*)(ws + WS_WGU2), 1, scr, r, lane); continue; } r -= I_GU;
+        if (r < I_DN) { transpose_item(KARG(ka, I_F1D) + oGU, DFF, DM, (bf16*)(ws + WS_WD1), 0, scr, r, lane); continue; } r -= I_DN;
+        if (r < I_DN) { transpose_item(KARG(ka, I_F2D) + oGU, DFF, DM, (bf16*)(ws + WS_WD2), 0, scr, r, lane); continue; } r -= I_DN;
+        if (r < I_IN) { transpose_item(KARG(ka, I_WIN) + oIN, DM, INC, (bf16*)(ws + WS_WIN), 0, scr, r, lane); continue; } r -= I_IN;
+        transpose_item(KARG(ka, I_WOUT) + oOUT, DM, DM, (bf16*)(ws + WS_WOUT), 0, scr, r, lane);
     }
     { v4u* z = (v4u*)((bf16*)(ws + WS_WIN) + (size_t)INC * DM); const int n16 = (INP - INC) * DM * 2 / 16;
       for (int i = gw * 64 + lane; i < n16; i += NGW * 64) z[i] = (v4u){0u, 0u, 0u, 0u}; }
@@ -409,16 +445,18 @@
     const int cp = tid & 127, tg = tid >> 7, c = 2 * cp;
     const float w0a = scw[c], w0b = scw[c + 1], w1a = scw[GW + c], w1b = scw[GW + c + 1], w2a = scw[2 * GW + c], w2b = scw[2 * GW + c + 1];
     const int ts = t0 + tg * 16;
-    float g2a = 0.f, g2b = 0.f, g1a = 0.f, g1b = 0.f;
-    const bf16* prow = P + (size_t)(b * SEQ) * INP;
-    if (ts >= 2) { const unsigned gc = *(const unsigned*)(prow + (size_t)(ts - 2) * INP + CA + 256 + c), xa = *(const unsigned*)(prow + (size_t)(ts - 2) * INP + CA + 512 + c); g2a = bflo(gc) * bflo(xa); g2b = bfhi(gc) * bfhi(xa); }
-    if (ts >= 1) { const unsigned gc = *(const unsigned*)(prow + (size_t)(ts - 1) * INP + CA + 256 + c), xa = *(const unsigned*)(prow + (size_t)(ts - 1) * INP + CA + 512 + c); g1a = bflo(gc) * bflo(xa); g1b = bfhi(gc) * bfhi(xa); }
-#pragma unroll 4
+    const bf16* prow = P + (size_t)(b * SEQ) * INP + CA;
+    unsigned gb[16], gc[18], xa[18];
+#pragma unroll
+    for (int i = 0; i < 18; ++i) { const int tk = ts - 2 + i;
+        if (tk >= 0) { gc[i] = *(const unsigned*)(prow + (size_t)tk * INP + 256 + c); xa[i] = *(const unsigned*)(prow + (size_t)tk * INP + 512 + c); } else { gc[i] = 0u; xa[i] = 0u; } }
+#pragma unroll
+    for (int i = 0; i < 16; ++i) gb[i] = *(const unsigned*)(prow + (size_t)(ts + i) * INP + c);
+    float g2a = bflo(gc[0]) * bflo(xa[0]), g2b = bfhi(gc[0]) * bfhi(xa[0]), g1a = bflo(gc[1]) * bflo(xa[1]), g1b = bfhi(gc[1]) * bfhi(xa[1]);
+#pragma unroll
     for (int i = 0; i < 16; ++i) {
-        const bf16* pr = prow + (size_t)(ts + i) * INP + CA;
-        const unsigned gb = *(const unsigned*)(pr + c), gc = *(const unsigned*)(pr + 256 + c), xa = *(const unsigned*)(pr + 512 + c);
-        const float g0a = bflo(gc) * bflo(xa), g0b = bfhi(gc) * bfhi(xa);
-        const float ya = bflo(gb) * (w0a * g2a + w1a * g1a + w2a * g0a), yb = bfhi(gb) * (w0b * g2b + w1b * g1b + w2b * g0b);
+        const float g0a = bflo(gc[i + 2]) * bflo(xa[i + 2]), g0b = bfhi(gc[i + 2]) * bfhi(xa[i + 2]);
+        const float ya = bflo(gb[i]) * (w0a * g2a + w1a * g1a + w2a * g0a), yb = bfhi(gb[i]) * (w0b * g2b + w1b * g1b + w2b * g0b);
         *(unsigned*)(ycat + (size_t)(b * SEQ + ts + i) * DM + c) = pk2(ya, yb);
         g2a = g1a; g2b = g1b; g1a = g0a; g1b = g0b;
     }
@@ -428,11 +466,18 @@
     const int b = unit >> 5, t0 = (unit & 31) * 64;
     LAS float* L = (LAS float*)lds;
     const bf16* prow = P + (size_t)(b * SEQ) * INP + CD;
-    for (int idx = tid; idx < 94 * 128; idx += 512) {
-        const int s = idx >> 7, cp = idx & 127, tok = t0 - 30 + s; float ga = 0.f, gb = 0.f;
-        if (tok >= 0) { const unsigned z1 = *(const unsigned*)(prow + (size_t)tok * INP + 2 * cp), z2 = *(const unsigned*)(prow + (size_t)tok * INP + 256 + 2 * cp);
-            ga = bflo(z1) * sigmoid_f(bflo(z2)); gb = bfhi(z1) * sigmoid_f(bfhi(z2)); }
-        L[s * 256 + 2 * cp] = ga; L[s * 256 + 2 * cp + 1] = gb;
+    {
+        bf16x8 z1v[6], z2v[6];
+#pragma unroll
+        for (int q = 0; q < 6; ++q) { const int idx = tid + 512 * q, s = idx >> 5, c8 = (idx & 31) * 8, tok = t0 - 30 + s;
+            if (idx < 94 * 32 && tok >= 0) { z1v[q] = *(const bf16x8*)(prow + (size_t)tok * INP + c8); z2v[q] = *(const bf16x8*)(prow + (size_t)tok * INP + 256 + c8); }
+            else { for (int e = 0; e < 8; ++e) { z1v[q][e] = 0; z2v[q][e] = 0; } } }
+#pragma unroll
+        for (int q = 0; q < 6; ++q) { const int idx = tid + 512 * q, s = idx >> 5, c8 = (idx & 31) * 8;
+            if (idx < 94 * 32) { float g[8];
+#pragma unroll
+                for (int e = 0; e < 8; ++e) g[e] = sx(z1v[q][e]) * sigmoid_f(sx(z2v[q][e]));
+                *(LAS f32x4*)(L + s * 256 + c8) = (f32x4){g[0], g[1], g[2], g[3]}; *(LAS f32x4*)(L + s * 256 + c8 + 4) = (f32x4){g[4], g[5], g[6], g[7]}; } }
     }
     __syncthreads();
     const int c = tid & 255, tg = tid >> 8;
@@ -478,17 +523,26 @@
     const int b = unit >> 4, n = unit & 15, tok0 = b * SEQ + n * 128;
     LAS bf16* VT = (LAS bf16*)lds;
     {
-        const f32x4 gw4 = ((const f32x4*)lnw)[lane], gb4 = ((const f32x4*)lnb)[lane];
-#pragma unroll 4
+        float gwv[4], gbv[4];
+#pragma unroll
+        for (int e = 0; e < 4; ++e) { gwv[e] = lnw[lane + 64 * e]; gbv[e] = lnb[lane + 64 * e]; }
+        unsigned short vin[16][4];
+#pragma unroll
+        for (int i = 0; i < 16; ++i)
+#pragma unroll
+            for (int e = 0; e < 4; ++e) vin[i][e] = P[(size_t)(tok0 + wave * 16 + i) * INP + CB + 256 + lane + 64 * e];
+#pragma unroll
         for (int i = 0; i < 16; ++i) {
-            const int s = wave * 16 + i; const v2u w = *(const v2u*)(P + (size_t)(tok0 + s) * INP + CB + 256 + 4 * lane);
-            const f32x4 v = (f32x4){bflo(w.x), bfhi(w.x), bflo(w.y), bfhi(w.y)};
-            const float mean = wave_sum((v.x + v.y) + (v.z + v.w)) * (1.f / 256.f);
-            const f32x4 d = v - mean; const float var = wave_sum((d.x * d.x + d.y * d.y) + (d.z * d.z + d.w * d.w)) * (1.f / 256.f);
-            const float rstd = __builtin_amdgcn_rsqf(var + LN_EPS);
-            const f32x4 o = (d * rstd) * gw4 + gb4;
-            VT[(4 * lane + 0) * 136 + s] = (bf16)f2bf(o.x); VT[(4 * lane + 1) * 136 + s] = (bf16)f2bf(o.y);
-            VT[(4 * lane + 2) * 136 + s] = (bf16)f2bf(o.z); VT[(4 * lane + 3) * 136 + s] = (bf16)f2bf(o.w);
+            const int s = wave * 16 + i; float v[4];
+#pragma unroll
+            for (int e = 0; e < 4; ++e) v[e] = bf2f(vin[i][e]);
+            const float mean = wave_sum((v[0] + v[1]) + (v[2] + v[3])) * (1.f / 256.f);
+            float q = 0.f;
+#pragma unroll
+            for (int e = 0; e < 4; ++e) { v[e] -= mean; q += v[e] * v[e]; }
+            const float rstd = __builtin_amdgcn_rsqf(wave_sum(q) * (1.f / 256.f) + LN_EPS);
+#pragma unroll
+            for (int e = 0; e < 4; ++e) VT[(lane + 64 * e) * 136 + s] = (bf16)f2bf((v[e] * rstd) * gwv[e] + gbv[e]);
         }
     }
     __syncthreads();
@@ -501,10 +555,17 @@
         for (int e = 0; e < 16; ++e) { acc0[e] = 0.f; acc1[e] = 0.f; }
         const int nks = 2 * (i + 1), t = 32 * i + r;
         const float* wrow = sgw + ((size_t)h * 128 + t) * 128;
-        for (int ks = 0; ks < nks; ++ks) {
+        f32x4 wa[8], wb[8];
+#pragma unroll
+        for (int ks = 0; ks < 8; ++ks) if (ks < nks) { wa[ks] = *(const f32x4*)(wrow + 16 * ks + 8 * hh); wb[ks] = *(const f32x4*)(wrow + 16 * ks + 8 * hh + 4); }
+        unsigned short u0[16], u1[16]; float bs[16];
+#pragma unroll
+        for (int reg = 0; reg < 16; ++reg) { const int tt = 32 * i + (reg & 3) + 8 * (reg >> 2) + 4 * hh; const size_t tok = (size_t)(tok0 + tt);
+            u0[reg] = P[tok * INP + CB + 64 * h + r]; u1[reg] = P[tok * INP + CB + 64 * h + r + 32]; bs[reg] = sgb[h * 128 + tt]; }
+#pragma unroll
+        for (int ks = 0; ks < 8; ++ks) if (ks < nks) {
             const int s0 = 16 * ks + 8 * hh;
-            const f32x4 wa = *(const f32x4*)(wrow + s0), wb = *(const f32x4*)(wrow + s0 + 4);
-            float wv[8] = {wa.x, wa.y, wa.z, wa.w, wb.x, wb.y, wb.z, wb.w};
+            const float wv[8] = {wa[ks].x, wa[ks].y, wa[ks].z, wa[ks].w, wb[ks].x, wb[ks].y, wb[ks].z, wb[ks].w};
             bf16x8 A;
 #pragma unroll
             for (int e = 0; e < 8; ++e) A[e] = (short)f2bf((s0 + e <= t) ? wv[e] : 0.f);
@@ -514,12 +575,10 @@
         }
 #pragma unroll
         for (int reg = 0; reg < 16; ++reg) {
-            const int row = (reg & 3) + 8 * (reg >> 2) + 4 * hh, tt = 32 * i + row; const size_t tok = (size_t)(tok0 + tt);
-            const float bias = sgb[h * 128 + tt];
+            const int tt = 32 * i + (reg & 3) + 8 * (reg >> 2) + 4 * hh; const size_t tok = (size_t)(tok0 + tt);
             const int c0 = 64 * h + r;
-            const float u0 = bf2f(P[tok * INP + CB + c0]), u1 = bf2f(P[tok * INP + CB + c0 + 32]);
-            ycat[tok * DM + 256 + c0] = (bf16)f2bf(u0 * (acc0[reg] + bias));
-            ycat[tok * DM + 256 + c0 + 32] = (bf16)f2bf(u1 * (acc1[reg] + bias));
+            ycat[tok * DM + 256 + c0] = (bf16)f2bf(bf2f(u0[reg]) * (acc0[reg] + bs[reg]));
+            ycat[tok * DM + 256 + c0 + 32] = (bf16)f2bf(bf2f(u1[reg]) * (acc1[reg] + bs[reg]));
         }
     }
     __syncthreads();
@@ -540,24 +599,34 @@
     }
     return acc;
 }
+typedef __bf16 bf16x2v __attribute__((ext_vector_type(2)));
+__device__ __forceinline__ float dot2(unsigned a, unsigned b, float c) { return __builtin_amdgcn_fdot2_f32_bf16(__builtin_bit_cast(bf16x2v, a), __builtin_bit_cast(bf16x2v, b), c, false); }
 __device__ __forceinline__ float quad_sum(float v) {
     v += __builtin_bit_cast(float, __builtin_amdgcn_update_dpp(0, __builtin_bit_cast(int, v), 0xB1, 0xf, 0xf, true));
     v += __builtin_bit_cast(float, __builtin_amdgcn_update_dpp(0, __builtin_bit_cast(int, v), 0x4E, 0xf, 0xf, true));
     return v;
 }
-__device__ __forceinline__ float sx(short v) { return __builtin_bit_cast(float, (unsigned)(unsigned short)v << 16); }
-#define WG_BAR() do { asm volatile("s_waitcnt vmcnt(0) lgkmcnt(0)" ::: "memory"); __builtin_amdgcn_s_barrier(); asm volatile("" ::: "memory"); } while (0)
+#define WG_BAR() do { asm volatile("s_waitcnt lgkmcnt(0)" ::: "memory"); __builtin_amdgcn_s_barrier(); asm volatile("" ::: "memory"); } while (0)
 
 __device__ __forceinline__ void rwkv_chunk_unit(const bf16* P, const RwkvW& W, unsigned char* ws, LAS unsigned char* lds, int unit, int tid, int wave, int lane) {
     const int b = unit >> 5, cidx = unit & 31, t0 = cidx * 64;
     const bf16* prow = P + (size_t)(b * SEQ) * INP + CC;
     LAS bf16* Lb = (LAS bf16*)(lds + X_L);
-    for (int idx = tid; idx < 64 * 128; idx += 512) {
-        const int tt = idx >> 7, j = idx & 127, tok = t0 + tt;
-        const float cur = bf2f(prow[(size_t)tok * INP + 768 + j]); const float prev = tok > 0 ? bf2f(prow[(size_t)(tok - 1) * INP + 768 + j]) : 0.f;
-        const float xs = cur + (prev - cur) * W.mu[768 + j];
-        float o; if (j < 32) o = tanhf(xs); else if (j < 64) o = xs; else o = sigmoid_f(xs);
-        Lb[tt * 128 + j] = (bf16)f2bf(o);
+    {
+        bf16x8 cu[2], pv[2];
+#pragma unroll
+        for (int q = 0; q < 2; ++q) { const int idx = tid + 512 * q, tt = idx >> 4, j0 = (idx & 15) * 8, tok = t0 + tt;
+            cu[q] = *(const bf16x8*)(prow + (size_t)tok * INP + 768 + j0);
+            if (tok > 0) pv[q] = *(const bf16x8*)(prow + (size_t)(tok - 1) * INP + 768 + j0); else { for (int e = 0; e < 8; ++e) pv[q][e] = 0; } }
+#pragma unroll
+        for (int q = 0; q < 2; ++q) { const int idx = tid + 512 * q, tt = idx >> 4, j0 = (idx & 15) * 8;
+            const f32x4 m0 = *(const f32x4*)(W.mu + 768 + j0), m1 = *(const f32x4*)(W.mu + 768 + j0 + 4); const float mu8[8] = {m0.x, m0.y, m0.z, m0.w, m1.x, m1.y, m1.z, m1.w};
+            float o[8];
+#pragma unroll
+            for (int e = 0; e < 8; ++e) { const float cur = sx(cu[q][e]), prev = sx(pv[q][e]); const float xs = cur + (prev - cur) * mu8[e];
+                o[e] = (j0 < 32) ? (1.0f - 2.0f * __builtin_amdgcn_rcpf(1.0f + fexp(2.0f * xs))) : (j0 < 64) ? xs : sigmoid_f(xs); }
+            v4u w; w.x = pk2(o[0], o[1]); w.y = pk2(o[2], o[3]); w.z = pk2(o[4], o[5]); w.w = pk2(o[6], o[7]);
+            *(LAS v4u*)(Lb + tt * 128 + j0) = w; }
     }
     __syncthreads();
     const int tg = wave;
@@ -574,23 +643,30 @@
         const size_t rc = (size_t)((b * NH + h) * 32 + cidx);
         unsigned char* rec = ws + WS_REC + rc * REC_BYTES;
         const size_t tokb = (size_t)(b * SEQ + t0 + 8 * tg);
+        const int ts = t0 + 8 * tg;
+        unsigned wup2[16], aup2[16], gup2[32];
+#pragma unroll
+        for (int j = 0; j < 16; ++j) { wup2[j] = pg8::cvt_pk_bf16(W.wup[(2 * j) * GW + ch], W.wup[(2 * j + 1) * GW + ch]); aup2[j] = pg8::cvt_pk_bf16(W.aup[(2 * j) * GW + ch], W.aup[(2 * j + 1) * GW + ch]); }
+#pragma unroll
+        for (int j = 0; j < 32; ++j) gup2[j] = pg8::cvt_pk_bf16(W.gup[(2 * j) * GW + ch], W.gup[(2 * j + 1) * GW + ch]);
+        unsigned short xr9[9], xk9[9], xv9[9];
+        { const bf16* q0 = prow + (size_t)(ts > 0 ? ts - 1 : 0) * INP + ch;
+          xr9[0] = q0[0]; xk9[0] = q0[256]; xv9[0] = q0[512];
+          if (ts == 0) { xr9[0] = 0; xk9[0] = 0; xv9[0] = 0; }
+          const bf16* q1 = prow + (size_t)ts * INP + ch;
+#pragma unroll
+          for (int i = 0; i < 8; ++i) { xr9[i + 1] = q1[i * INP]; xk9[i + 1] = q1[i * INP + 256]; xv9[i + 1] = q1[i * INP + 512]; } }
+        const float w0 = W.w0[ch], mur = W.mu[ch], muk = W.mu[256 + ch], muv = W.mu[512 + ch], a0 = W.a0[ch], kkc = W.kk[ch], kac = W.ka[ch], rkc = W.rk[ch];
         float lw8[8];
         {
-            float wup[32];
-#pragma unroll
-            for (int j = 0; j < 32; ++j) wup[j] = W.wup[j * GW + ch];
-            const float w0 = W.w0[ch];
 #pragma unroll
             for (int i = 0; i < 8; ++i) {
-                const LAS bf16x8* Lr = (const LAS bf16x8*)(Lb + (8 * tg + i) * 128);
+                const LAS v4u* Lr = (const LAS v4u*)(Lb + (8 * tg + i) * 128);
                 float z0 = w0, z1 = 0.f;
 #pragma unroll
-                for (int q = 0; q < 4; q += 2) { const bf16x8 x = Lr[q], y = Lr[q + 1];
-#pragma unroll
-                    for (int e = 0; e < 8; ++e) { z0 += sx(x[e]) * wup[8 * q + e]; z1 += sx(y[e]) * wup[8 * q + 8 + e]; } }
-                const float nz = -(z0 + z1); const float sp = fmaxf(nz, 0.f) + log1pf(__expf(-fabsf(nz)));
-                lw8[i] = -__expf(-sp - 0.5f);
-                asm volatile("" ::: "memory");
+                for (int q = 0; q < 4; ++q) { const v4u x = Lr[q]; z0 = dot2(x.x, wup2[4 * q], z0); z1 = dot2(x.y, wup2[4 * q + 1], z1); z0 = dot2(x.z, wup2[4 * q + 2], z0); z1 = dot2(x.w, wup2[4 * q + 3], z1); }
+                const float nz = -(z0 + z1); const float sp = fmaxf(nz, 0.f) + 0.6931471805599453f * __builtin_amdgcn_logf(1.0f + fexp(-fabsf(nz)));
+                lw8[i] = -fexp(-sp - 0.5f);
             }
         }
         float lc[8]; { float run = 0.f;
@@ -601,56 +677,40 @@
         float off = 0.f, ltot = 0.f;
 #pragma unroll
         for (int g = 0; g < 8; ++g) { const float tv = PTOT[g * 64 + c]; ltot += tv; off += (g < tg) ? tv : 0.f; }
-        if (tg == 0) ((float*)(rec + 24576))[c] = __expf(ltot);
+        if (tg == 0) ((float*)(rec + 24576))[c] = fexp(ltot);
         {
-            float gup[64];
-#pragma unroll
-            for (int j = 0; j < 64; ++j) gup[j] = W.gup[j * GW + ch];
 #pragma unroll
             for (int i = 0; i < 8; ++i) {
-                const LAS bf16x8* Lr = (const LAS bf16x8*)(Lb + (8 * tg + i) * 128 + 64);
+                const LAS v4u* Lr = (const LAS v4u*)(Lb + (8 * tg + i) * 128 + 64);
                 float g0 = 0.f, g1 = 0.f;
 #pragma unroll
-                for (int q = 0; q < 8; q += 2) { const bf16x8 x = Lr[q], y = Lr[q + 1];
-#pragma unroll
-                    for (int e = 0; e < 8; ++e) { g0 += sx(x[e]) * gup[8 * q + e]; g1 += sx(y[e]) * gup[8 * q + 8 + e]; } }
-                Gg[(tokb + i) * GW + ch] = (bf16)f2bf(g0 + g1);
-                asm volatile("" ::: "memory");
+                for (int q = 0; q < 8; ++q) { const v4u x = Lr[q]; g0 = dot2(x.x, gup2[4 * q], g0); g1 = dot2(x.y, gup2[4 * q + 1], g1); g0 = dot2(x.z, gup2[4 * q + 2], g0); g1 = dot2(x.w, gup2[4 * q + 3], g1); }
+                Gg[(tokb + i) * GW + ch] = (bf16)pg8::cvt_pk_bf16(g0 + g1, 0.f);
             }
         }
         {
-            float aup[32];
-#pragma unroll
-            for (int j = 0; j < 32; ++j) aup[j] = W.aup[j * GW + ch];
-            const float mur = W.mu[ch], muk = W.mu[256 + ch], muv = W.mu[512 + ch], a0 = W.a0[ch], kkc = W.kk[ch], kac = W.ka[ch], rkc = W.rk[ch];
-            const int ts = t0 + 8 * tg;
-            float pr = 0.f, pk = 0.f, pv = 0.f;
-            if (ts > 0) { const bf16* q = prow + (size_t)(ts - 1) * INP; pr = bf2f(q[ch]); pk = bf2f(q[256 + ch]); pv = bf2f(q[512 + ch]); }
 #pragma unroll
             for (int i = 0; i < 8; ++i) {
-                const bf16* q = prow + (size_t)(ts + i) * INP;
-                const float cr = bf2f(q[ch]), ck = bf2f(q[256 + ch]), cv = bf2f(q[512 + ch]);
+                const float cr = bf2f(xr9[i + 1]), ck = bf2f(xk9[i + 1]), cv = bf2f(xv9[i + 1]), pr = bf2f(xr9[i]), pk = bf2f(xk9[i]), pv = bf2f(xv9[i]);
                 const float rr = cr + (pr - cr) * mur, k = ck + (pk - ck) * muk, v = cv + (pv - cv) * muv;
-                pr = cr; pk = ck; pv = cv;
-                const LAS bf16x8* Lr = (const LAS bf16x8*)(Lb + (8 * tg + i) * 128 + 32);
+                const LAS v4u* Lr = (const LAS v4u*)(Lb + (8 * tg + i) * 128 + 32);
                 float z0 = a0, z1 = 0.f;
 #pragma unroll
-                for (int q2 = 0; q2 < 4; q2 += 2) { const bf16x8 x = Lr[q2], y = Lr[q2 + 1];
-#pragma unroll
-                    for (int e = 0; e < 8; ++e) { z0 += sx(x[e]) * aup[8 * q2 + e]; z1 += sx(y[e]) * aup[8 * q2 + 8 + e]; } }
+                for (int q = 0; q < 4; ++q) { const v4u x = Lr[q]; z0 = dot2(x.x, aup2[4 * q], z0); z1 = dot2(x.y, aup2[4 * q + 1], z1); z0 = dot2(x.z, aup2[4 * q + 2], z0); z1 = dot2(x.w, aup2[4 * q + 3], z1); }
                 const float asig = sigmoid_f(z0 + z1);
-                float kk = k * kkc; const float nrm = sqrtf(wave_sum(kk * kk)); kk = kk / fmaxf(nrm, 1e-12f);
+                float kk = k * kkc; kk = kk * __builtin_amdgcn_rsqf(fmaxf(wave_sum(kk * kk), 1e-24f));
                 const float k2 = k * (1.f + (asig - 1.f) * kac);
                 const float bon = wave_sum(rr * k2 * rkc);
-                const float rq = bf2f(f2bf(rr)), kq = bf2f(f2bf(k2)), kkq = bf2f(f2bf(kk)), bq = bf2f(f2bf(kk * asig));
-                const unsigned vq = f2bf(v);
+                const unsigned prk = pg8::cvt_pk_bf16(rr, k2), pkb = pg8::cvt_pk_bf16(kk, kk * asig);
+                const float rq = bflo(prk), kq = bfhi(prk), kkq = bflo(pkb), bq = bfhi(pkb);
+                const unsigned vq = pg8::cvt_pk_bf16(v, v) & 0xffffu;
                 Vg[(tokb + i) * GW + ch] = (bf16)vq;
                 if ((tidh & 63) == 0) Bon[(tokb + i) * NH + h] = bon;
                 const int t = 8 * tg + i; const float Lt = off + lc[i], Lm = Lt - lw8[i];
-                const float eL = __expf(Lt), eLm = __expf(Lm), enL = __expf(-Lt), eCL = __expf(ltot - Lt);
-                PAt[t * XS + c] = (bf16)f2bf(-kkq * eLm); PRt[t * XS + c] = (bf16)f2bf(rq * eL); PBt[t * XS + c] = (bf16)f2bf(bq * enL); PKt[t * XS + c] = (bf16)f2bf(kq * enL);
-                PVT[c * XS + t] = (bf16)vq; PBH[c * XS + t] = (bf16)f2bf(bq * eCL); PKH[c * XS + t] = (bf16)f2bf(kq * eCL);
-                asm volatile("" ::: "memory");
+                const float eL = fexp(Lt), eLm = fexp(Lm), enL = fexp(-Lt), eCL = fexp(ltot - Lt);
+                { const unsigned w1 = pg8::cvt_pk_bf16(-kkq * eLm, rq * eL), w2 = pg8::cvt_pk_bf16(bq * enL, kq * enL);
+                  PAt[t * XS + c] = (bf16)w1; PRt[t * XS + c] = (bf16)(w1 >> 16); PBt[t * XS + c] = (bf16)w2; PKt[t * XS + c] = (bf16)(w2 >> 16); }
+                { const unsigned w3 = pg8::cvt_pk_bf16(bq * eCL, kq * eCL); PVT[c * XS + t] = (bf16)vq; PBH[c * XS + t] = (bf16)w3; PKH[c * XS + t] = (bf16)(w3 >> 16); }
             }
         }
         WG_BAR();
@@ -696,18 +756,20 @@
             for (int m = 0; m < 16; ++m) { zr[m] = 0.f; xr[m] = (col < 64) ? bf2f(PAt[(4 * m + s) * XS + col]) : PX2[(4 * m + s) * NPS + (col - 64)]; }
 #pragma unroll
             for (int t = 0; t < 64; ++t) {
-                const int nm = (t + 3) >> 2;
-                float p0 = (s == (t & 3)) ? xr[t >> 2] : 0.f, p1 = 0.f;
-#pragma unroll
-                for (int m4 = 0; m4 < (nm + 3) / 4; ++m4) {
-                    const f32x4 nv = *(const LAS f32x4*)(PNP + t * NPS + s * 16 + 4 * m4);
-                    p0 += nv.x * zr[4 * m4]; if (4 * m4 + 1 < nm) p1 += nv.y * zr[4 * m4 + 1]; if (4 * m4 + 2 < nm) p0 += nv.z * zr[4 * m4 + 2]; if (4 * m4 + 3 < nm) p1 += nv.w * zr[4 * m4 + 3];
-                }
-                const float tot = quad_sum(p0 + p1);
+                const int nm = (t + 3) >> 2, ml = (t - 1) >> 2;
+                float nvv[16];
+#pragma unroll
+                for (int m4 = 0; m4 < (nm + 3) / 4; ++m4) { const f32x4 nv = *(const LAS f32x4*)(PNP + t * NPS + s * 16 + 4 * m4); nvv[4 * m4] = nv.x; nvv[4 * m4 + 1] = nv.y; nvv[4 * m4 + 2] = nv.z; nvv[4 * m4 + 3] = nv.w; }
+                float pa[4] = {(s == (t & 3)) ? xr[t >> 2] : 0.f, 0.f, 0.f, 0.f};
+#pragma unroll
+                for (int m = 0; m < nm; ++m) if (m != ml) pa[m & 3] += nvv[m] * zr[m];
+                float p = (pa[0] + pa[1]) + (pa[2] + pa[3]);
+                if (t > 0) p += nvv[ml] * zr[ml];
+                const float tot = quad_sum(p);
                 zr[t >> 2] = (s == (t & 3)) ? tot : zr[t >> 2];
             }
 #pragma unroll
-            for (int m = 0; m < 16; ++m) PZT[col * XS + 4 * m + s] = (bf16)f2bf(zr[m]);
+            for (int m = 0; m < 16; m += 2) { const unsigned w = pg8::cvt_pk_bf16(zr[m], zr[m + 1]); PZT[col * XS + 4 * m + s] = (bf16)w; PZT[col * XS + 4 * m + 4 + s] = (bf16)(w >> 16); }
         }
         WG_BAR();
         {
@@ -753,58 +815,49 @@
     const unsigned char* recs = ws + WS_REC + (size_t)bh * 32 * REC_BYTES;
     bf16* st0 = (bf16*)(ws + WS_ST0) + (size_t)bh * 32 * 4096;
     const int r = lane & 31, hh = lane >> 5;
+    const bool compute = (wave == 0 || wave == 6); const int ct = (wave == 6) ? 1 : 0;
     if (wave >= 1 && wave <= 5) dma_record(recs + (size_t)(wave - 1) * REC_BYTES, lds + (wave - 1) * REC_BYTES, lane);
-    f32x16 S[2][2];
+    f32x16 S[2];
 #pragma unroll
     for (int a = 0; a < 2; ++a)
 #pragma unroll
-        for (int b2 = 0; b2 < 2; ++b2)
-#pragma unroll
-            for (int e = 0; e < 16; ++e) S[a][b2][e] = 0.f;
+        for (int e = 0; e < 16; ++e) S[a][e] = 0.f;
 #pragma nounroll
     for (int c = 0; c < 32; ++c) {
         const int sl = c % 5;
         if (wave == 1 + sl) asm volatile("s_waitcnt vmcnt(0)" ::: "memory");
         asm volatile("s_waitcnt lgkmcnt(0)" ::: "memory"); __builtin_amdgcn_s_barrier(); asm volatile("" ::: "memory");
-        if (wave == 0) {
+        if (compute) {
             const LAS unsigned char* slot = lds + sl * REC_BYTES;
             bf16* so = st0 + (size_t)c * 4096;
-            bf16x8 Bf[2][2][2];
+            typedef unsigned u32x4v __attribute__((ext_vector_type(4)));
+            bf16x8 Bf[2][2];
 #pragma unroll
             for (int jt = 0; jt < 2; ++jt)
 #pragma unroll
-                for (int ct = 0; ct < 2; ++ct) {
-#pragma unroll
-                    for (int g = 0; g < 4; ++g) { v2u w; w.x = pk2(S[jt][ct][4 * g], S[jt][ct][4 * g + 1]); w.y = pk2(S[jt][ct][4 * g + 2], S[jt][ct][4 * g + 3]);
-                        *(v2u*)(so + (32 * ct + r) * 64 + 32 * jt + 8 * g + 4 * hh) = w;
-                        Bf[jt][ct][g >> 1][4 * (g & 1) + 0] = (short)(w.x & 0xffff); Bf[jt][ct][g >> 1][4 * (g & 1) + 1] = (short)(w.x >> 16);
-                        Bf[jt][ct][g >> 1][4 * (g & 1) + 2] = (short)(w.y & 0xffff); Bf[jt][ct][g >> 1][4 * (g & 1) + 3] = (short)(w.y >> 16); }
-                }
-            f32x16 Sn[2][2];
+                for (int s2 = 0; s2 < 2; ++s2) { u32x4v w;
+                    w.x = pg8::cvt_pk_bf16(S[jt][8 * s2 + 0], S[jt][8 * s2 + 1]); w.y = pg8::cvt_pk_bf16(S[jt][8 * s2 + 2], S[jt][8 * s2 + 3]);
+                    w.z = pg8::cvt_pk_bf16(S[jt][8 * s2 + 4], S[jt][8 * s2 + 5]); w.w = pg8::cvt_pk_bf16(S[jt][8 * s2 + 6], S[jt][8 * s2 + 7]);
+                    Bf[jt][s2] = __builtin_bit_cast(bf16x8, w);
+                    *(v2u*)(so + (32 * ct + r) * 64 + 32 * jt + 16 * s2 + 4 * hh) = (v2u){w.x, w.y};
+                    *(v2u*)(so + (32 * ct + r) * 64 + 32 * jt + 16 * s2 + 8 + 4 * hh) = (v2u){w.z, w.w}; }
+            f32x16 Sn[2];
 #pragma unroll
             for (int jo = 0; jo < 2; ++jo) {
-                f32x4 wc[4];
-#pragma unroll
-                for (int g = 0; g < 4; ++g) wc[g] = *(const LAS f32x4*)(slot + 24576 + (32 * jo + 8 * g + 4 * hh) * 4);
-#pragma unroll
-                for (int ct = 0; ct < 2; ++ct) {
-                    f32x16 acc;
-#pragma unroll
-                    for (int g = 0; g < 4; ++g) { const f32x4 nv = *(const LAS f32x4*)(slot + 8192 + (((jo * 2 + ct) * 4 + g) * 64 + lane) * 16);
-#pragma unroll
-                        for (int e = 0; e < 4; ++e) acc[4 * g + e] = nv[e] + wc[g][e] * S[jo][ct][4 * g + e]; }
-#pragma unroll
-                    for (int jt = 0; jt < 2; ++jt)
-#pragma unroll
-                        for (int s2 = 0; s2 < 2; ++s2) { const bf16x8 av = *(const LAS bf16x8*)(slot + ((jo * 2 + jt) * 2 + s2) * 1024 + lane * 16);
-                            acc = __builtin_amdgcn_mfma_f32_32x32x16_bf16(av, Bf[jt][ct][s2], acc, 0, 0, 0); }
-                    Sn[jo][ct] = acc;
-                }
+                f32x16 acc;
+#pragma unroll
+                for (int g = 0; g < 4; ++g) { const f32x4 wc = *(const LAS f32x4*)(slot + 24576 + (32 * jo + 8 * g + 4 * hh) * 4);
+                    const f32x4 nv = *(const LAS f32x4*)(slot + 8192 + (((jo * 2 + ct) * 4 + g) * 64 + lane) * 16);
+#pragma unroll
+                    for (int e = 0; e < 4; ++e) acc[4 * g + e] = nv[e] + wc[e] * S[jo][4 * g + e]; }
+#pragma unroll
+                for (int jt = 0; jt < 2; ++jt)
+#pragma unroll
+                    for (int s2 = 0; s2 < 2; ++s2) { const bf16x8 av = *(const LAS bf16x8*)(slot + ((jo * 2 + jt) * 2 + s2) * 1024 + lane * 16);
+                        acc = __builtin_amdgcn_mfma_f32_32x32x16_bf16(av, Bf[jt][s2], acc, 0, 0, 0); }
+                Sn[jo] = acc;
             }
-#pragma unroll
-            for (int a = 0; a < 2; ++a)
-#pragma unroll
-                for (int b2 = 0; b2 < 2; ++b2) S[a][b2] = Sn[a][b2];
+            S[0] = Sn[0]; S[1] = Sn[1];
         } else if (c >= 1 && c + 4 < 32 && wave == 1 + ((c + 4) % 5)) {
             dma_record(recs + (size_t)(c + 4) * REC_BYTES, lds + ((c + 4) % 5) * REC_BYTES, lane);
         }
@@ -817,14 +870,24 @@
     const size_t rc = (size_t)((b * NH + h) * 32 + cidx);
     const bf16* st0 = (const bf16*)(ws + WS_ST0) + rc * 4096; const bf16* gy = (const bf16*)(ws + WS_GY) + rc * 4096; const float* hy = (const float*)(ws + WS_HYV) + rc * 4096;
     const bf16* Vg = (const bf16*)(ws + WS_V); const bf16* Gg = (const bf16*)(ws + WS_G); const float* Bon = (const float*)(ws + WS_BONUS);
+    const size_t tok = (size_t)(b * SEQ + cidx * 64 + 32 * nt + r);
+    const float bon = Bon[tok * NH + h];
+    v2u vvp[2][4], ggp[2][4]; f32x4 hyv[2][4]; bf16x8 avv[2][4], bvv[4];
+#pragma unroll
+    for (int ks = 0; ks < 4; ++ks) bvv[ks] = *(const bf16x8*)(gy + (32 * nt + r) * 64 + 16 * ks + 8 * hh);
+#pragma unroll
+    for (int mt = 0; mt < 2; ++mt)
+#pragma unroll
+        for (int g = 0; g < 4; ++g) { const int i0 = 64 * h + 32 * mt + 8 * g + 4 * hh;
+            hyv[mt][g] = *(const f32x4*)(hy + (((mt * 2 + nt) * 4 + g) * 64 + lane) * 4); avv[mt][g] = *(const bf16x8*)(st0 + (32 * mt + r) * 64 + 16 * g + 8 * hh);
+            vvp[mt][g] = *(const v2u*)(Vg + tok * GW + i0); ggp[mt][g] = *(const v2u*)(Gg + tok * GW + i0); }
     f32x16 acc[2];
 #pragma unroll
     for (int mt = 0; mt < 2; ++mt) {
 #pragma unroll
-        for (int g = 0; g < 4; ++g) { const f32x4 x = *(const f32x4*)(hy + (((mt * 2 + nt) * 4 + g) * 64 + lane) * 4); acc[mt][4 * g] = x.x; acc[mt][4 * g + 1] = x.y; acc[mt][4 * g + 2] = x.z; acc[mt][4 * g + 3] = x.w; }
-#pragma unroll
-        for (int ks = 0; ks < 4; ++ks) { const bf16x8 av = *(const bf16x8*)(st0 + (32 * mt + r) * 64 + 16 * ks + 8 * hh), bv = *(const bf16x8*)(gy + (32 * nt + r) * 64 + 16 * ks + 8 * hh);
-            acc[mt] = __builtin_amdgcn_mfma_f32_32x32x16_bf16(av, bv, acc[mt], 0, 0, 0); }
+        for (int g = 0; g < 4; ++g) { acc[mt][4 * g] = hyv[mt][g].x; acc[mt][4 * g + 1] = hyv[mt][g].y; acc[mt][4 * g + 2] = hyv[mt][g].z; acc[mt][4 * g + 3] = hyv[mt][g].w; }
+#pragma unroll
+        for (int ks = 0; ks < 4; ++ks) acc[mt] = __builtin_amdgcn_mfma_f32_32x32x16_bf16(avv[mt][ks], bvv[ks], acc[mt], 0, 0, 0);
     }
     float s1 = 0.f;
 #pragma unroll
@@ -839,15 +902,13 @@
         for (int e = 0; e < 16; ++e) { const float d = acc[mt][e] - mean; s2 += d * d; }
     s2 += __shfl_xor(s2, 32);
     const float rstd = __builtin_amdgcn_rsqf(s2 * (1.f / 64.f) + GN_EPS);
-    const size_t tok = (size_t)(b * SEQ + cidx * 64 + 32 * nt + r);
-    const float bon = Bon[tok * NH + h];
 #pragma unroll
     for (int mt = 0; mt < 2; ++mt)
 #pragma unroll
         for (int g = 0; g < 4; ++g) {
             const int i0 = 64 * h + 32 * mt + 8 * g + 4 * hh;
             const f32x4 gw = *(const f32x4*)(lnw + i0), gb = *(const f32x4*)(lnb + i0);
-            const v2u vv = *(const v2u*)(Vg + tok * GW + i0), gg = *(const v2u*)(Gg + tok * GW + i0);
+            const v2u vv = vvp[mt][g], gg = ggp[mt][g];
             const float o0 = ((acc[mt][4 * g] - mean) * rstd * gw.x + gb.x + bon * bflo(vv.x)) * bflo(gg.x);
             const float o1 = ((acc[mt][4 * g + 1] - mean) * rstd * gw.y + gb.y + bon * bfhi(vv.x)) * bfhi(gg.x);
             const float o2 = ((acc[mt][4 * g + 2] - mean) * rstd * gw.z + gb.z + bon * bflo(vv.y)) * bflo(gg.y);
@@ -861,62 +922,77 @@
 __global__ void __launch_bounds__(NWAVES * 64, 2) mega_fwd(Args args) {
     extern __shared__ __attribute__((aligned(16))) unsigned char lds_raw[];
     LAS unsigned char* lds = (LAS unsigned char*)lds_raw;
-    const int G = gridDim.x, bx = blockIdx.x;
-    const int vcu = (G % 8 == 0) ? (bx % 8) * (G / 8) + bx / 8 : bx;
-    const int NGW = G * NWAVES;
-    unsigned char* ws = args.ws;
+    const CAS char* ka0 = (const CAS char*)__builtin_amdgcn_kernarg_segment_ptr();
+    unsigned char* ws0 = *(unsigned char* const CAS*)(ka0 + 8 * (N_IN + 1));
     volatile LAS unsigned* MISC = (volatile LAS unsigned*)(lds + MISC_OFF);
     for (int u = threadIdx.x; u < (LDS_BYTES - LDSCTL_OFF) / 4; u += NWAVES * 64) ((LAS unsigned*)(lds + LDSCTL_OFF))[u] = 0u;
     __syncthreads();
-    XcdBarrier bar; bar.bar = (unsigned*)(ws + WS_CTL) + CW_BAR; bar.x = 0; bar.st = nullptr;
-    if (MK_ONE_LAUNCH) bar = xcd_barrier_post((unsigned*)(ws + WS_CTL) + CW_BAR, MISC + 8);
-    const int lo = args.ph_lo, hi = args.ph_hi;
+    XcdBarrier bar; bar.bar = (unsigned*)(ws0 + WS_CTL) + CW_BAR; bar.x = 0; bar.st = nullptr;
+    if (MK_ONE_LAUNCH) bar = xcd_barrier_post((unsigned*)(ws0 + WS_CTL) + CW_BAR, MISC + 8);
+    const int lo = *(const int CAS*)(ka0 + 8 * (N_IN + 2)), hi = *(const int CAS*)(ka0 + 8 * (N_IN + 2) + 4);
 #define IN(k) (lo <= (k) && (k) < hi)
 #define SEAM(k) do { if (MK_ONE_LAUNCH && IN(k) && IN((k) + 1)) xcd_barrier(bar); } while (0)
-
-    float* X = args.out;
-    bf16* HB = (bf16*)(ws + WS_HB); bf16* PH = (bf16*)(ws + WS_PH); bf16* Y = (bf16*)(ws + WS_Y); bf16* YCAT = HB;
-
-#pragma nounroll
-    for (int p = lo; p < hi; ++p) {
-        const int l = (p == 0) ? 0 : (p - 1) / PH_PER_LAYER, k = (p == 0) ? -1 : (p - 1) % PH_PER_LAYER;
-        int tid = threadIdx.x; asm volatile("" : "+v"(tid));
-        const int lane = tid & 63, wave = __builtin_amdgcn_readfirstlane(tid >> 6), gw = vcu * NWAVES + wave;
-        if (k == 0 || k == 9) {
-            pg8::Gemm g{HB, (const bf16*)(ws + (k == 0 ? WS_WGU1 : WS_WGU2)), M, 2 * DFF, DM}; pg8::StaticOrder S; S.init(M, 2 * DFF, G, bx); pg8::EpiSwiGLU E{PH, DFF};
-            if (!DBG_NO_GEMM) pg8::gemm_phase<pg8::EpiSwiGLU, pg8::StaticOrder, true, true>(lds, g, S, E, tid);
-        } else if (k == 1 || k == 3 || k == 7 || k == 10) {
-            const bf16* A = (k == 3) ? HB : (k == 7 ? YCAT : PH);
-            const size_t wo = (k == 1) ? WS_WD1 : (k == 3) ? WS_WIN : (k == 7) ? WS_WOUT : WS_WD2;
-            const int N = (k == 3) ? INP : DM, K = (k == 1 || k == 10) ? DFF : DM;
-            pg8::Gemm g{A, (const bf16*)(ws + wo), M, N, K}; pg8::StaticOrder S; S.init(M, N, G, bx); pg8::EpiBf16 E{(k == 3) ? PH : Y, N};
-            if (!DBG_NO_GEMM) pg8::gemm_phase<pg8::EpiBf16, pg8::StaticOrder, true, true>(lds, g, S, E, tid);
-        } else if (k == -1) {
-            convert_weights(args, 0, lds, gw, NGW, wave, lane);
-            row_phase(args.in[I_X], X, nullptr, nullptr, 0.f, args.in[I_F1PRE], HB, gw, NGW, lane);
-        } else if (k == 2 || k == 8 || k == 11) {
-            if (k == 11 && l + 1 < DEPTH) convert_weights(args, l + 1, lds, gw, NGW, wave, lane);
-            const float* gpost = (k == 2 ? args.in[I_F1POST] : k == 8 ? args.in[I_MIXPOST] : args.in[I_F2POST]) + l * DM;
-            const float* gnext = (k == 2) ? args.in[I_MIXPRE] + l * DM : (k == 8) ? args.in[I_F2PRE] + l * DM : ((l + 1 < DEPTH) ? args.in[I_F1PRE] + (l + 1) * DM : nullptr);
-            row_phase(X, X, Y, gpost, k == 8 ? 1.0f : 0.5f, gnext, HB, gw, NGW, lane);
-        } else if (k == 4) {
-            for (int u = vcu; u < 256 + 256 + 128 + 256; u += G) {
-                int ll = l; asm volatile("" : "+s"(ll)); int tid = threadIdx.x; asm volatile("" : "+v"(tid)); const int lane = tid & 63, wave = __builtin_amdgcn_readfirstlane(tid >> 6);
-                if (u < 256) {
-                    RwkvW RW{args.in[I_MU] + ll * 896, args.in[I_W0] + ll * GW, args.in[I_WUP] + ll * 32 * GW, args.in[I_A0] + ll * GW, args.in[I_AUP] + ll * 32 * GW, args.in[I_GUP] + ll * 64 * GW,
-                             args.in[I_KK] + ll * GW, args.in[I_KA] + ll * GW, args.in[I_RK] + ll * GW};
-                    if (!DBG_NO_PREP) rwkv_chunk_unit(PH, RW, ws, lds, u, tid, wave, lane); }
-                else if (u < 512) { if (!DBG_NO_D) mixD_unit(PH, args.in[I_CMW] + ll * 31 * GW, args.in[I_CMB] + ll * GW, args.in[I_CMLNW] + ll * GW, args.in[I_CMLNB] + ll * GW, YCAT, lds, u - 256, tid, wave, lane); }
-                else if (u < 640) { if (!DBG_NO_B) mixB_unit(PH, args.in[I_SGLNW] + ll * GW, args.in[I_SGLNB] + ll * GW, args.in[I_SGW] + (size_t)ll * NH * 128 * 128, args.in[I_SGB] + ll * NH * 128, YCAT, lds, u - 512, tid, wave, lane); }
-                else mixA_unit(PH, args.in[I_SCW] + ll * 3 * GW, YCAT, u - 640, tid);
-            }
-        } else if (k == 5) {
-            for (int u = vcu; u < BATCH * NH; u += G) { if (!DBG_NO_SCAN) rwkv_scan_unit(ws, lds, u, wave, lane); }
-        } else {
-            for (int u = vcu; u < M / 64; u += G) rwkv_out_unit(ws, args.in[I_RLNW] + l * GW, args.in[I_RLNB] + l * GW, YCAT, u, wave, lane);
-        }
-        if (MK_ONE_LAUNCH && p + 1 < hi) xcd_barrier(bar);
-    }
+#define PHASE_PROLOGUE() \
+        const CAS char* ka = ka0; asm volatile("" : "+s"(ka)); unsigned char* ws = ws0; asm volatile("" : "+s"(ws)); \
+        int G = gridDim.x, bx = blockIdx.x; asm volatile("" : "+s"(G), "+s"(bx)); \
+        const int vcu = (G % 8 == 0) ? (bx % 8) * (G / 8) + bx / 8 : bx, NGW = G * NWAVES; \
+        int tid = threadIdx.x; asm volatile("" : "+v"(tid)); const int lane = tid & 63, wave = __builtin_amdgcn_readfirstlane(tid >> 6), gw = vcu * NWAVES + wave; \
+        float* X = *(float* const CAS*)(ka + 8 * N_IN); bf16* HB = (bf16*)(ws + WS_HB); bf16* PH = (bf16*)(ws + WS_PH); bf16* Y = (bf16*)(ws + WS_Y); bf16* YCAT = HB; \
+        (void)vcu; (void)NGW; (void)lane; (void)gw; (void)X; (void)PH; (void)Y; (void)YCAT;
+#define GEMM_SWIGLU(WOFF) do { PHASE_PROLOGUE(); pg8::Gemm g{HB, (const bf16*)(ws + (WOFF)), M, 2 * DFF, DM}; pg8::StaticOrder S; S.init(M, 2 * DFF, G, bx); pg8::EpiSwiGLU E{PH, DFF}; \
+        for (int rep = 0; rep < REP_GEMM; ++rep) pg8::gemm_phase<pg8::EpiSwiGLU, pg8::StaticOrder, true, true>(lds, g, S, E, tid); } while (0)
+#define GEMM_BF16(A_, WOFF, N_, K_, O_) do { PHASE_PROLOGUE(); pg8::Gemm g{(A_), (const bf16*)(ws + (WOFF)), M, (N_), (K_)}; pg8::StaticOrder S; S.init(M, (N_), G, bx); pg8::EpiBf16 E{(O_), (N_)}; \
+        for (int rep = 0; rep < REP_GEMM; ++rep) pg8::gemm_phase<pg8::EpiBf16, pg8::StaticOrder, true, true>(lds, g, S, E, tid); } while (0)
+#define ROWS(GPOST, SCALE, GNEXT) do { row_phase(X, X, Y, (GPOST), (SCALE), (GNEXT), HB, gw, NGW, lane); } while (0)
+
+    if (IN(0)) { PHASE_PROLOGUE();
+        for (int rep = 0; rep < REP_CONV; ++rep) convert_weights(ka, ws, 0, lds, gw, NGW, wave, lane);
+        row_phase(KARG(ka, I_X), X, nullptr, nullptr, 0.f, KARG(ka, I_F1PRE), HB, gw, NGW, lane); }
+    SEAM(0);
+#define LAYER(l, pb) \
+    if (IN(pb + 0)) GEMM_SWIGLU(WS_WGU1);                                    \
+    SEAM(pb + 0); \
+    if (IN(pb + 1)) GEMM_BF16(PH, WS_WD1, DM, DFF, Y);                       \
+    SEAM(pb + 1); \
+    if (IN(pb + 2)) { PHASE_PROLOGUE(); ROWS(KARG(ka, I_F1POST) + l * DM, 0.5f, KARG(ka, I_MIXPRE) + l * DM); }     \
+    SEAM(pb + 2); \
+    if (IN(pb + 3)) GEMM_BF16(HB, WS_WIN, INP, DM, PH);                      \
+    SEAM(pb + 3); \
+    if (IN(pb + 4)) { PHASE_PROLOGUE();                                      \
+        for (int rep = 0; rep < REP_MIX; ++rep) \
+        for (int u = vcu; u < 256 + 256 + 128 + 256; u += G) { \
+            const CAS char* ka = ka0; asm volatile("" : "+s"(ka)); unsigned char* ws = ws0; asm volatile("" : "+s"(ws)); bf16* PH = (bf16*)(ws + WS_PH); bf16* YCAT = (bf16*)(ws + WS_HB); \
+            int tid = threadIdx.x; asm volatile("" : "+v"(tid)); const int lane = tid & 63, wave = __builtin_amdgcn_readfirstlane(tid >> 6); \
+            if (u < 256) { \
+                RwkvW RW{KARG(ka, I_MU) + l * 896, KARG(ka, I_W0) + l * GW, KARG(ka, I_WUP) + l * 32 * GW, KARG(ka, I_A0) + l * GW, KARG(ka, I_AUP) + l * 32 * GW, KARG(ka, I_GUP) + l * 64 * GW, \
+                         KARG(ka, I_KK) + l * GW, KARG(ka, I_KA) + l * GW, KARG(ka, I_RK) + l * GW}; \
+                for (int q = 0; q < REP_CH; ++q) rwkv_chunk_unit(PH, RW, ws, lds, u, tid, wave, lane); } \
+            else if (u < 512) { for (int q = 0; q < REP_D; ++q) mixD_unit(PH, KARG(ka, I_CMW) + l * 31 * GW, KARG(ka, I_CMB) + l * GW, KARG(ka, I_CMLNW) + l * GW, KARG(ka, I_CMLNB) + l * GW, YCAT, lds, u - 256, tid, wave, lane); } \
+            else if (u < 640) { for (int q = 0; q < REP_B; ++q) mixB_unit(PH, KARG(ka, I_SGLNW) + l * GW, KARG(ka, I_SGLNB) + l * GW, KARG(ka, I_SGW) + (size_t)l * NH * 128 * 128, KARG(ka, I_SGB) + l * NH * 128, YCAT, lds, u - 512, tid, wave, lane); } \
+            else { for (int q = 0; q < REP_A; ++q) mixA_unit(PH, KARG(ka, I_SCW) + l * 3 * GW, YCAT, u - 640, tid); } \
+        } } \
+    SEAM(pb + 4); \
+    if (IN(pb + 5)) { PHASE_PROLOGUE();                                      \
+        for (int rep = 0; rep < REP_X2; ++rep) for (int u = vcu; u < BATCH * NH; u += G) rwkv_scan_unit(ws, lds, u, wave, lane); } \
+    SEAM(pb + 5); \
+    if (IN(pb + 6)) { PHASE_PROLOGUE();                                      \
+        for (int rep = 0; rep < REP_X3; ++rep) for (int u = vcu; u < M / 64; u += G) rwkv_out_unit(ws, KARG(ka, I_RLNW) + l * GW, KARG(ka, I_RLNB) + l * GW, YCAT, u, wave, lane); } \
+    SEAM(pb + 6); \
+    if (IN(pb + 7)) GEMM_BF16(YCAT, WS_WOUT, DM, DM, Y);                     \
+    SEAM(pb + 7); \
+    if (IN(pb + 8)) { PHASE_PROLOGUE(); ROWS(KARG(ka, I_MIXPOST) + l * DM, 1.0f, KARG(ka, I_F2PRE) + l * DM); }     \
+    SEAM(pb + 8); \
+    if (IN(pb + 9)) GEMM_SWIGLU(WS_WGU2);                                    \
+    SEAM(pb + 9); \
+    if (IN(pb + 10)) GEMM_BF16(PH, WS_WD2, DM, DFF, Y);                      \
+    SEAM(pb + 10); \
+    if (IN(pb + 11)) { PHASE_PROLOGUE();                                     \
+        if (l + 1 < DEPTH) { for (int rep = 0; rep < REP_CONV; ++rep) convert_weights(ka, ws, l + 1, lds, gw, NGW, wave, lane); } \
+        ROWS(KARG(ka, I_F2POST) + l * DM, 0.5f, (l + 1 < DEPTH) ? KARG(ka, I_F1PRE) + (l + 1) * DM : nullptr); } \
+    SEAM(pb + 11);
+    LAYER(0, 1)
+    LAYER(1, 13)
+#undef LAYER
 #undef IN
 #undef SEAM
 }
```
